# Performance work log

Hardware: AMD Instinct MI355X
Metric: run time of the kernel (lower is better)

## Reference

```python
"""Two-layer hybrid decoder trunk with parallel head groups (Hymba-style) and adaLN conditioning.

Each layer:
  mixer sub-layer : h = RMSNorm(x)*(1+scale)+shift ; p = h @ W_in (one combined projection whose
                    columns are partitioned among three head groups)
                    A: chunked causal spatial gating unit (gMLP), 4 heads x 64
                    B: Griffin recurrent block (causal conv4 + RG-LRU), 6 blocks x 64
                    C: RWKV-7 time mixing (data-dependent decay, generalized delta-rule state), 6 heads x 64
                    y = concat(A,B,C) @ W_out ; x = x + gate * y
  channel sub-layer: h = RMSNorm(x)*(1+scale)+shift ; x = x + gate * ConvGLU-FFN(h)
Final RMSNorm.
Inputs : x (BATCH, SEQ, D_MODEL) f32, c (BATCH, D_MODEL) f32, per-layer weights stacked on a DEPTH axis.
Output : (BATCH, SEQ, D_MODEL).
"""
import jax, jax.numpy as jnp
from jax import lax

D_MODEL = 1024
BATCH = 8
SEQ = 4096
DEPTH = 2

HEAD_DIM = 64
D_A = D_MODEL // 4
D_B = 3 * D_MODEL // 8
D_C = 3 * D_MODEL // 8
D_MIX = D_A + D_B + D_C
N_HEADS_A = D_A // HEAD_DIM
N_BLOCKS_B = D_B // HEAD_DIM
N_HEADS_C = D_C // HEAD_DIM
CHUNK = 128
CONV_B = 4
LRU_C = 8.0
LORA_W = 64
LORA_A = 64
LORA_G = 128
D_FF = 2816
CONV_FF = 3
N_MOD = 6
EPS = 1e-6
LN_EPS = 1e-5
GN_EPS = 64e-5
P_A = 2 * D_A
P_B = 2 * D_B
P_C = 3 * D_C + LORA_W + LORA_A + LORA_G
P_IN = P_A + P_B + P_C


def rms_norm(x, g):
    xf = x.astype(jnp.float32)
    y = xf * lax.rsqrt(jnp.mean(xf * xf, axis=-1, keepdims=True) + EPS)
    return (y * g.astype(jnp.float32)).astype(x.dtype)


def causal_dwconv(x, w, b):
    k_w = w.shape[0]
    s = x.shape[1]
    xp = jnp.pad(x, ((0, 0), (k_w - 1, 0), (0, 0)))
    y = b + w[0] * xp[:, 0:s]
    for j in range(1, k_w):
        y = y + w[j] * xp[:, j:j + s]
    return y


def token_shift(x):
    return jnp.pad(x[:, :-1], ((0, 0), (1, 0), (0, 0)))


def chunked_sgu(p, ln_g, ln_b, w_s, b_s):
    z = jax.nn.gelu(p)
    u, v = jnp.split(z, 2, axis=-1)
    vf = v.astype(jnp.float32)
    mu = jnp.mean(vf, axis=-1, keepdims=True)
    var = jnp.mean(jnp.square(vf - mu), axis=-1, keepdims=True)
    v = ((vf - mu) * lax.rsqrt(var + LN_EPS) * ln_g.astype(jnp.float32) + ln_b.astype(jnp.float32)).astype(p.dtype)
    bn, s, _ = v.shape
    v = v.reshape(bn, s // CHUNK, CHUNK, N_HEADS_A, HEAD_DIM)
    mask = jnp.tril(jnp.ones((CHUNK, CHUNK), dtype=bool))
    w = jnp.where(mask, w_s, 0.0)
    mixed = jnp.einsum('hts,bnshd->bnthd', w, v) + b_s.T[None, None, :, :, None]
    return u * mixed.reshape(bn, s, D_A)


def rg_lru_block(p, conv_w, conv_b, w_ra, b_ra, w_ix, b_ix, lam):
    xr, yg = jnp.split(p, 2, axis=-1)
    xr = causal_dwconv(xr, conv_w, conv_b)
    bn, s, _ = xr.shape
    xh = xr.reshape(bn, s, N_BLOCKS_B, HEAD_DIM)
    r = jax.nn.sigmoid(jnp.einsum('bshi,hij->bshj', xh, w_ra).reshape(bn, s, D_B) + b_ra)
    i = jax.nn.sigmoid(jnp.einsum('bshi,hij->bshj', xh, w_ix).reshape(bn, s, D_B) + b_ix)
    log_a = (-LRU_C * r.astype(jnp.float32)) * jax.nn.softplus(-lam.astype(jnp.float32))
    a = jnp.exp(log_a)
    bterm = jnp.sqrt(-jnp.expm1(2.0 * log_a)) * (i * xr).astype(jnp.float32)

    def combine(left, right):
        a1, b1 = left
        a2, b2 = right
        return a1 * a2, a2 * b1 + b2

    _, h = lax.associative_scan(combine, (a, bterm), axis=1)
    return jax.nn.gelu(yg) * h.astype(p.dtype)


def rwkv7_time_mix(p, mu, w0, w2, a0, a2, g2, k_k, k_a, r_k, ln_w, ln_b):
    p = p + (token_shift(p) - p) * mu
    r, k, v, xw, xa, xg = jnp.split(
        p, [D_C, 2 * D_C, 3 * D_C, 3 * D_C + LORA_W, 3 * D_C + LORA_W + LORA_A], axis=-1)
    w = -jax.nn.softplus(-(w0 + jnp.tanh(xw) @ w2)) - 0.5
    decay = jnp.exp(-jnp.exp(w.astype(jnp.float32)))
    a = jax.nn.sigmoid(a0 + xa @ a2)
    g = jax.nn.sigmoid(xg) @ g2
    bn, s, _ = r.shape

    def heads(t):
        return t.astype(jnp.float32).reshape(bn, s, N_HEADS_C, HEAD_DIM)

    kk = heads(k * k_k)
    kk = kk * lax.rsqrt(jnp.maximum(jnp.sum(kk * kk, axis=-1, keepdims=True), 1e-24))
    k = k * (1.0 + (a - 1.0) * k_a)
    rh, kh, vh, wh, ah = heads(r), heads(k), heads(v), heads(decay), heads(a)

    def step(state, inp):
        r_t, w_t, k_t, v_t, kk_t, a_t = inp
        sa = jnp.einsum('bhvk,bhk->bhv', state, kk_t)
        state = (state * w_t[:, :, None, :]
                 - sa[..., :, None] * (kk_t * a_t)[..., None, :]
                 + v_t[..., :, None] * k_t[..., None, :])
        return state, jnp.einsum('bhvk,bhk->bhv', state, r_t)

    seq_first = [jnp.moveaxis(t, 1, 0) for t in (rh, wh, kh, vh, kk, ah)]
    state0 = jnp.zeros((bn, N_HEADS_C, HEAD_DIM, HEAD_DIM), jnp.float32)
    _, out = lax.scan(step, state0, tuple(seq_first))
    out = jnp.moveaxis(out, 0, 1)
    mean = jnp.mean(out, axis=-1, keepdims=True)
    var = jnp.mean(jnp.square(out - mean), axis=-1, keepdims=True)
    out = ((out - mean) * lax.rsqrt(var + GN_EPS) * ln_w.astype(jnp.float32).reshape(N_HEADS_C, HEAD_DIM)
           + ln_b.astype(jnp.float32).reshape(N_HEADS_C, HEAD_DIM))
    bonus = jnp.sum(rh * kh * r_k.astype(jnp.float32), axis=-1, keepdims=True) * vh
    out = (out + bonus).reshape(bn, s, D_C).astype(p.dtype)
    return out * g


def conv_glu_ffn(h, w_up, conv_w, conv_b, w_down):
    gate, val = jnp.split(h @ w_up, 2, axis=-1)
    gate = causal_dwconv(gate, conv_w, conv_b)
    return (jax.nn.silu(gate) * val) @ w_down


def setup_inputs(seed: int = 0) -> dict:
    key = jax.random.key(seed)
    ks = jax.random.split(key, 40)
    f32 = jnp.float32
    nrm = lambda k, shape, s: jax.random.normal(k, shape, f32) * s
    L = DEPTH
    u_a = jax.random.uniform(ks[15], (L, D_B), f32, 0.9, 0.999)
    s_a = u_a ** (1.0 / LRU_C)
    return {
        "x": nrm(ks[0], (BATCH, SEQ, D_MODEL), 1.0),
        "c": nrm(ks[1], (BATCH, D_MODEL), 1.0),
        "w_mod": nrm(ks[2], (L, D_MODEL, N_MOD * D_MODEL), 0.5 * D_MODEL ** -0.5),
        "b_mod": nrm(ks[3], (L, N_MOD * D_MODEL), 0.02),
        "norm_mix": 1.0 + nrm(ks[4], (L, D_MODEL), 0.02),
        "w_in": nrm(ks[5], (L, D_MODEL, P_IN), D_MODEL ** -0.5),
        "w_out": nrm(ks[6], (L, D_MIX, D_MODEL), D_MIX ** -0.5),
        "sgu_ln_g": 1.0 + nrm(ks[7], (L, D_A), 0.02),
        "sgu_ln_b": nrm(ks[8], (L, D_A), 0.02),
        "sgu_w": nrm(ks[9], (L, N_HEADS_A, CHUNK, CHUNK), 0.05),
        "sgu_b": 1.0 + nrm(ks[10], (L, N_HEADS_A, CHUNK), 0.02),
        "lru_conv_w": nrm(ks[11], (L, CONV_B, D_B), CONV_B ** -0.5),
        "lru_conv_b": nrm(ks[12], (L, D_B), 0.02),
        "lru_w_a": nrm(ks[13], (L, N_BLOCKS_B, HEAD_DIM, HEAD_DIM), HEAD_DIM ** -0.5),
        "lru_b_a": nrm(ks[14], (L, D_B), 0.02),
        "lru_w_x": nrm(ks[16], (L, N_BLOCKS_B, HEAD_DIM, HEAD_DIM), HEAD_DIM ** -0.5),
        "lru_b_x": nrm(ks[17], (L, D_B), 0.02),
        "lru_lambda": jnp.log(s_a) - jnp.log1p(-s_a),
        "rwkv_mu": jax.random.uniform(ks[18], (L, P_C), f32, 0.0, 1.0),
        "rwkv_w0": jax.random.uniform(ks[19], (L, D_C), f32, -6.0, -1.0),
        "rwkv_w2": nrm(ks[20], (L, LORA_W, D_C), 0.5 * LORA_W ** -0.5),
        "rwkv_a0": nrm(ks[21], (L, D_C), 0.1),
        "rwkv_a2": nrm(ks[22], (L, LORA_A, D_C), 0.5 * LORA_A ** -0.5),
        "rwkv_g2": nrm(ks[23], (L, LORA_G, D_C), LORA_G ** -0.5),
        "rwkv_k_k": 0.85 + nrm(ks[24], (L, D_C), 0.02),
        "rwkv_k_a": 1.0 + nrm(ks[25], (L, D_C), 0.02),
        "rwkv_r_k": nrm(ks[26], (L, N_HEADS_C, HEAD_DIM), 0.1),
        "rwkv_ln_w": 1.0 + nrm(ks[27], (L, D_C), 0.02),
        "rwkv_ln_b": nrm(ks[28], (L, D_C), 0.02),
        "norm_ffn": 1.0 + nrm(ks[29], (L, D_MODEL), 0.02),
        "ffn_w_up": nrm(ks[30], (L, D_MODEL, 2 * D_FF), D_MODEL ** -0.5),
        "ffn_conv_w": nrm(ks[31], (L, CONV_FF, D_FF), CONV_FF ** -0.5),
        "ffn_conv_b": nrm(ks[32], (L, D_FF), 0.02),
        "ffn_w_down": nrm(ks[33], (L, D_FF, D_MODEL), D_FF ** -0.5),
        "norm_final": 1.0 + nrm(ks[34], (D_MODEL,), 0.02),
    }


def reference(x, c, w_mod, b_mod, norm_mix, w_in, w_out,
              sgu_ln_g, sgu_ln_b, sgu_w, sgu_b,
              lru_conv_w, lru_conv_b, lru_w_a, lru_b_a, lru_w_x, lru_b_x, lru_lambda,
              rwkv_mu, rwkv_w0, rwkv_w2, rwkv_a0, rwkv_a2, rwkv_g2, rwkv_k_k, rwkv_k_a,
              rwkv_r_k, rwkv_ln_w, rwkv_ln_b,
              norm_ffn, ffn_w_up, ffn_conv_w, ffn_conv_b, ffn_w_down, norm_final):
    c_act = jax.nn.silu(c)
    for l in range(DEPTH):
        mod = c_act @ w_mod[l] + b_mod[l]
        sh1, sc1, gt1, sh2, sc2, gt2 = [m[:, None, :] for m in jnp.split(mod, N_MOD, axis=-1)]
        h = rms_norm(x, norm_mix[l]) * (1.0 + sc1) + sh1
        p = h @ w_in[l]
        p_a, p_b, p_c = jnp.split(p, [P_A, P_A + P_B], axis=-1)
        y_a = chunked_sgu(p_a, sgu_ln_g[l], sgu_ln_b[l], sgu_w[l], sgu_b[l])
        y_b = rg_lru_block(p_b, lru_conv_w[l], lru_conv_b[l], lru_w_a[l], lru_b_a[l],
                           lru_w_x[l], lru_b_x[l], lru_lambda[l])
        y_c = rwkv7_time_mix(p_c, rwkv_mu[l], rwkv_w0[l], rwkv_w2[l], rwkv_a0[l], rwkv_a2[l],
                             rwkv_g2[l], rwkv_k_k[l], rwkv_k_a[l], rwkv_r_k[l],
                             rwkv_ln_w[l], rwkv_ln_b[l])
        y = jnp.concatenate([y_a, y_b, y_c], axis=-1) @ w_out[l]
        x = x + gt1 * y
        h = rms_norm(x, norm_ffn[l]) * (1.0 + sc2) + sh2
        x = x + gt2 * conv_glu_ffn(h, ffn_w_up[l], ffn_conv_w[l], ffn_conv_b[l], ffn_w_down[l])
    return rms_norm(x, norm_final)
```

## Files before the change

### kernel.hip

```cpp
#include <hip/hip_runtime.h>
#include <hip/hip_cooperative_groups.h>
#include <cstdio>
#include <cstdint>
namespace pg8 {
#define PG8_LAS __attribute__((address_space(3)))
typedef unsigned short bf16_t;
typedef short bf16x8 __attribute__((ext_vector_type(8)));
typedef float f32x4 __attribute__((ext_vector_type(4)));
typedef unsigned u32x4 __attribute__((ext_vector_type(4)));
constexpr int BM = 256, BK = 64, HALF = 128, HTB = HALF * BK * 2  , STAGE_BYTES = 8 * HTB, NXCD = 8, WGM = 8;

__host__ __device__ __forceinline__ int lds_byte(int r, int c) { const int st = (r >> 4) * 2 + (c >> 5), rr = r & 15, cc = c & 31, ob = rr * 64 + cc * 2; return st * 1024 + (ob ^ (((ob >> 9) & 1) << 5)); }
__host__ __device__ __forceinline__ void stage_rc(int b, int& R, int& C) { const int st = b / 1024, sb = b % 1024, swz = sb ^ (((sb >> 9) & 1) << 5); R = (st >> 1) * 16 + swz / 64; C = (st & 1) * 32 + (swz % 64) / 2; }
__host__ __device__ __forceinline__ int perm32(int rho) { const int n = rho >> 4, i = rho & 15; return 8 * (i >> 2) + 4 * n + (i & 3); }

struct Unit { int pm, pn; };
struct Gemm { const bf16_t* A; const bf16_t* Bt; int M, N, K; };

struct StaticOrder {
    int nM, nN, nwg, G, c;
    __host__ __device__ void init(int M, int N, int G_, int c_) { nM = M / BM; nN = N / BM; nwg = nM * nN; G = G_; c = c_; }
    __host__ __device__ bool next(int i, Unit& u) const {
        const long L = (long)i * G + c; if (L >= nwg) return false;
        int wgid = (int)L; { const int q = nwg / NXCD, r = nwg % NXCD, xcd = wgid % NXCD, off = wgid / NXCD; wgid = (xcd < r ? xcd * (q + 1) : r * (q + 1) + (xcd - r) * q) + off; }
        const int nig = WGM * nN, gid = wgid / nig, fm = gid * WGM, gsz = (nM - fm) < WGM ? (nM - fm) : WGM;
        u.pm = fm + ((wgid % nig) % gsz); u.pn = (wgid % nig) / gsz; return true;
    }
    __device__ __forceinline__ void a_ready(const Unit&) const {}
    __device__ __forceinline__ void done(const Unit&) const {}
};

__device__ __forceinline__ unsigned cvt_pk_bf16(float lo, float hi) { unsigned r; asm volatile("v_cvt_pk_bf16_f32 %0, %1, %2" : "=v"(r) : "v"(lo), "v"(hi)); return r; }
typedef float f32x2 __attribute__((ext_vector_type(2)));
__device__ __forceinline__ f32x2 gelu_pk(f32x2 v) {
    const f32x2 av = __builtin_elementwise_abs(v), d = av * 0.2316418882f + 1.0f;
    f32x2 t; t.x = __builtin_amdgcn_rcpf(d.x); t.y = __builtin_amdgcn_rcpf(d.y);
    f32x2 q = t * 0.5307027145f + (-0.7265760135f); q = q * t + 0.7107068705f; q = q * t + (-0.142248368f); q = q * t + 0.127414796f; q = q * t;
    const f32x2 s = (v * v) * (-0.72134752044f);
    f32x2 e; e.x = __builtin_amdgcn_exp2f(s.x); e.y = __builtin_amdgcn_exp2f(s.y);
    const f32x2 m = v * (q * e), r = v - m;
    f32x2 o; o.x = v.x < 0.f ? m.x : r.x; o.y = v.y < 0.f ? m.y : r.y; return o;
}

template <int ACT  > struct EpiBf16 {
    static constexpr bool PERM = true, AFTER_DRAIN = false; static_assert(ACT == 0 || ACT == 1, "EpiBf16: ACT is 0 (none) or 1 (gelu_pk)");
    bf16_t* O; int ldc; const float* bias; int split_cols; size_t split_stride; float scale0;
    __device__ __forceinline__ void operator()(const f32x4 (&acc)[2][2][4][2], const Unit& u, int wr, int wc, int fr, int fq) const {
        const int row0 = u.pm * BM + wr * 64 + fr; int colt = u.pn * BM; bf16_t* base = O;
        float sc = 1.f; if (split_cols) { const int t = colt / split_cols; base += (size_t)t * split_stride; colt -= t * split_cols; if (t == 0) sc = scale0; }
        const int col0 = colt + wc * 32 + 8 * fq, bcol0 = u.pn * BM + wc * 32 + 8 * fq;
        f32x4 bv[2][2];
#pragma unroll
        for (int bj = 0; bj < 2; ++bj)
#pragma unroll
            for (int n = 0; n < 2; ++n) bv[bj][n] = bias ? *(const f32x4*)(bias + bcol0 + bj * HALF + 4 * n) : (f32x4){0.f, 0.f, 0.f, 0.f};
#pragma unroll
        for (int ai = 0; ai < 2; ++ai)
#pragma unroll
            for (int m = 0; m < 4; ++m) { bf16_t* rowp = base + (size_t)(row0 + ai * HALF + m * 16) * ldc + col0;
#pragma unroll
                for (int bj = 0; bj < 2; ++bj) { f32x4 v0 = acc[ai][bj][m][0] + bv[bj][0], v1 = acc[ai][bj][m][1] + bv[bj][1];
                    if (ACT == 1) { f32x2 a = gelu_pk((f32x2){v0[0], v0[1]}), b = gelu_pk((f32x2){v0[2], v0[3]}), c = gelu_pk((f32x2){v1[0], v1[1]}), d = gelu_pk((f32x2){v1[2], v1[3]});
                        v0 = (f32x4){a.x, a.y, b.x, b.y}; v1 = (f32x4){c.x, c.y, d.x, d.y}; }
                    v0 = v0 * sc; v1 = v1 * sc; u32x4 w; w.x = cvt_pk_bf16(v0[0], v0[1]); w.y = cvt_pk_bf16(v0[2], v0[3]); w.z = cvt_pk_bf16(v1[0], v1[1]); w.w = cvt_pk_bf16(v1[2], v1[3]);
                    *(u32x4*)(rowp + bj * HALF) = w; } }
    }
};

typedef unsigned u32x2v __attribute__((ext_vector_type(2)));

struct EpiRes {
    static constexpr bool PERM = false, AFTER_DRAIN = false;
    const float* base; float* out; int ldc; const float* gate; int gate_ld; int rows_per_batch;
    __device__ __forceinline__ void operator()(const f32x4 (&acc)[2][2][4][2], const Unit& u, int wr, int wc, int fr, int fq) const {
        const int row0 = u.pm * BM + wr * 64 + fr, col0 = u.pn * BM + wc * 32 + 4 * fq;
        const float* gp = gate + (size_t)((u.pm * BM) / rows_per_batch) * gate_ld + col0;
        f32x4 gv[2][2];
#pragma unroll
        for (int bj = 0; bj < 2; ++bj)
#pragma unroll
            for (int n = 0; n < 2; ++n) gv[bj][n] = *(const f32x4*)(gp + bj * HALF + n * 16);
        f32x4 pre[3][2][2];
#define ER_LOAD(slot, g_) do { const size_t off_ = (size_t)(row0 + ((g_) >> 2) * HALF + ((g_) & 3) * 16) * ldc + col0; _Pragma("unroll") for (int bj = 0; bj < 2; ++bj) _Pragma("unroll") for (int n = 0; n < 2; ++n) pre[slot][bj][n] = *(const f32x4*)(base + off_ + bj * HALF + n * 16); } while (0)
        ER_LOAD(0, 0); ER_LOAD(1, 1);
#pragma unroll
        for (int g = 0; g < 8; ++g) { const int ai = g >> 2, m = g & 3; const size_t off = (size_t)(row0 + ai * HALF + m * 16) * ldc + col0;
            if (g + 2 < 8) ER_LOAD((g + 2) % 3, g + 2);
#pragma unroll
            for (int bj = 0; bj < 2; ++bj)
#pragma unroll
                for (int n = 0; n < 2; ++n) *(f32x4*)(out + off + bj * HALF + n * 16) = pre[g % 3][bj][n] + gv[bj][n] * acc[ai][bj][m][n]; }
#undef ER_LOAD
    }
};
struct EpiGV {
    static constexpr bool PERM = true, AFTER_DRAIN = false;
    bf16_t* G; bf16_t* V; int ldc;
    __device__ __forceinline__ void operator()(const f32x4 (&acc)[2][2][4][2], const Unit& u, int wr, int wc, int fr, int fq) const {
        const int row0 = u.pm * BM + wr * 64 + fr, col0 = u.pn * HALF + wc * 32 + 8 * fq;
#pragma unroll
        for (int ai = 0; ai < 2; ++ai)
#pragma unroll
            for (int m = 0; m < 4; ++m) { const size_t off = (size_t)(row0 + ai * HALF + m * 16) * ldc + col0;
#pragma unroll
                for (int bj = 0; bj < 2; ++bj) { const f32x4 v0 = acc[ai][bj][m][0], v1 = acc[ai][bj][m][1];
                    u32x4 w; w.x = cvt_pk_bf16(v0[0], v0[1]); w.y = cvt_pk_bf16(v0[2], v0[3]); w.z = cvt_pk_bf16(v1[0], v1[1]); w.w = cvt_pk_bf16(v1[2], v1[3]);
                    *(u32x4*)((bj ? V : G) + off) = w; } }
    }
};

__device__ __forceinline__ float xrow16_sum(float x) {
    auto s = __builtin_amdgcn_permlane16_swap(__float_as_uint(x), __float_as_uint(x), false, false);
    x = __uint_as_float(s[0]) + __uint_as_float(s[1]);
    auto t = __builtin_amdgcn_permlane32_swap(__float_as_uint(x), __float_as_uint(x), false, false);
    return __uint_as_float(t[0]) + __uint_as_float(t[1]);
}
__device__ __forceinline__ void load_rstd8(const float* SS, int row0, int fq, float inv_n, float eps, float (&rstd)[8]) {
    f32x4 p[8];
#pragma unroll
    for (int g = 0; g < 8; ++g) p[g] = *(const f32x4*)(SS + (size_t)(row0 + (g >> 2) * HALF + (g & 3) * 16) * 16 + 4 * fq);
#pragma unroll
    for (int g = 0; g < 8; ++g) rstd[g] = __builtin_amdgcn_rsqf(xrow16_sum((p[g][0] + p[g][1]) + (p[g][2] + p[g][3])) * inv_n + eps);
}
struct EpiResNorm {
    static constexpr bool PERM = false, AFTER_DRAIN = false;
    const float* base; float* out; int ldc; const float* gate; int gate_ld; int rows_per_batch; bf16_t* XS; const float* gamma; const float* sc; float* SS;
    __device__ __forceinline__ void operator()(const f32x4 (&acc)[2][2][4][2], const Unit& u, int wr, int wc, int fr, int fq) const {
        const int row0 = u.pm * BM + wr * 64 + fr, col0 = u.pn * BM + wc * 32 + 4 * fq;
        const int b = (u.pm * BM) / rows_per_batch;
        const float* gp = gate + (size_t)b * gate_ld + col0; const float* sp = sc + (size_t)b * gate_ld + col0;
        f32x4 gv[2][2], gs[2][2];
#pragma unroll
        for (int bj = 0; bj < 2; ++bj)
#pragma unroll
            for (int n = 0; n < 2; ++n) { gv[bj][n] = *(const f32x4*)(gp + bj * HALF + n * 16); gs[bj][n] = *(const f32x4*)(gamma + col0 + bj * HALF + n * 16) * (*(const f32x4*)(sp + bj * HALF + n * 16) + 1.f); }
        f32x4 pre[3][2][2];
#define ER_LOAD(slot, g_) do { const size_t off_ = (size_t)(row0 + ((g_) >> 2) * HALF + ((g_) & 3) * 16) * ldc + col0; _Pragma("unroll") for (int bj = 0; bj < 2; ++bj) _Pragma("unroll") for (int n = 0; n < 2; ++n) pre[slot][bj][n] = *(const f32x4*)(base + off_ + bj * HALF + n * 16); } while (0)
        ER_LOAD(0, 0); ER_LOAD(1, 1);
#pragma unroll
        for (int g = 0; g < 8; ++g) { const int ai = g >> 2, m = g & 3; const size_t off = (size_t)(row0 + ai * HALF + m * 16) * ldc + col0;
            if (g + 2 < 8) ER_LOAD((g + 2) % 3, g + 2);
            float ssq = 0.f;
#pragma unroll
            for (int bj = 0; bj < 2; ++bj)
#pragma unroll
                for (int n = 0; n < 2; ++n) { const f32x4 o = pre[g % 3][bj][n] + gv[bj][n] * acc[ai][bj][m][n];
                    *(f32x4*)(out + off + bj * HALF + n * 16) = o;
                    const f32x4 xs = o * gs[bj][n]; u32x2v w; w.x = cvt_pk_bf16(xs[0], xs[1]); w.y = cvt_pk_bf16(xs[2], xs[3]);
                    *(u32x2v*)(XS + off + bj * HALF + n * 16) = w;
                    ssq += (o[0] * o[0] + o[1] * o[1]) + (o[2] * o[2] + o[3] * o[3]); }
            ssq = xrow16_sum(ssq);
            if (fq == 0) SS[(size_t)(row0 + ai * HALF + m * 16) * 16 + 4 * u.pn + wc] = ssq; }
#undef ER_LOAD
    }
};
struct EpiBf16N {
    static constexpr bool PERM = true, AFTER_DRAIN = false;
    bf16_t* O; int ldc; const float* SS; const float* SW; int sw_ld; int rows_per_batch;
    __device__ __forceinline__ void operator()(const f32x4 (&acc)[2][2][4][2], const Unit& u, int wr, int wc, int fr, int fq) const {
        const int row0 = u.pm * BM + wr * 64 + fr, col0 = u.pn * BM + wc * 32 + 8 * fq;
        float rstd[8]; load_rstd8(SS, row0, fq, 1.f / 1024.f, 1e-6f, rstd);
        const float* swp = SW + (size_t)((u.pm * BM) / rows_per_batch) * sw_ld + col0;
        f32x4 sw[2][2];
#pragma unroll
        for (int bj = 0; bj < 2; ++bj)
#pragma unroll
            for (int n = 0; n < 2; ++n) sw[bj][n] = *(const f32x4*)(swp + bj * HALF + 4 * n);
#pragma unroll
        for (int ai = 0; ai < 2; ++ai)
#pragma unroll
            for (int m = 0; m < 4; ++m) { bf16_t* rowp = O + (size_t)(row0 + ai * HALF + m * 16) * ldc + col0; const float rs = rstd[ai * 4 + m];
#pragma unroll
                for (int bj = 0; bj < 2; ++bj) { const f32x4 v0 = acc[ai][bj][m][0] * rs + sw[bj][0], v1 = acc[ai][bj][m][1] * rs + sw[bj][1];
                    u32x4 w; w.x = cvt_pk_bf16(v0[0], v0[1]); w.y = cvt_pk_bf16(v0[2], v0[3]); w.z = cvt_pk_bf16(v1[0], v1[1]); w.w = cvt_pk_bf16(v1[2], v1[3]);
                    *(u32x4*)(rowp + bj * HALF) = w; } }
    }
};

template <int CTRL> __device__ __forceinline__ float dpp_keep(float old, float src) {
    return __builtin_bit_cast(float, __builtin_amdgcn_update_dpp(__builtin_bit_cast(int, old), __builtin_bit_cast(int, src), CTRL, 0xf, 0xf, false)); }
template <int CTRL> __device__ __forceinline__ float dpp_mov(float src) { return __builtin_bit_cast(float, __builtin_amdgcn_mov_dpp(__builtin_bit_cast(int, src), CTRL, 0xf, 0xf, true)); }
struct EpiGLU {
    static constexpr bool PERM = true, AFTER_DRAIN = false;
    bf16_t* H; int ldc; const float* cw; const float* cb; float* TG; float* HG; float* HV; PG8_LAS float* tail;
    const float* SS; const float* SW; int sw_ld; int rows_per_batch;
    __device__ __forceinline__ void operator()(const f32x4 (&acc)[2][2][4][2], const Unit& u, int wr, int wc, int fr, int fq) const {
        asm volatile("" : "+v"(fr), "+v"(fq));
        const int row0 = u.pm * BM + wr * 64 + fr, cl = wc * 32 + 8 * fq, col0 = u.pn * HALF + cl;
        f32x4 (&ac)[2][2][4][2] = const_cast<f32x4 (&)[2][2][4][2]>(acc);
        { float rstd[8]; load_rstd8(SS, row0, fq, 1.f / 1024.f, 1e-6f, rstd);
          const float* swp = SW + (size_t)((u.pm * BM) / rows_per_batch) * sw_ld + u.pn * BM + cl;
#pragma unroll
          for (int bj = 0; bj < 2; ++bj)
#pragma unroll
              for (int n = 0; n < 2; ++n) { const f32x4 swv = *(const f32x4*)(swp + bj * HALF + 4 * n);
#pragma unroll
                  for (int ai = 0; ai < 2; ++ai)
#pragma unroll
                      for (int m = 0; m < 4; ++m) ac[ai][bj][m][n] = ac[ai][bj][m][n] * rstd[ai * 4 + m] + swv; } }
#define GN(ai_, m_, n_) (acc[ai_][0][m_][n_])
#define VN(ai_, m_, n_) (acc[ai_][1][m_][n_])
        if (fr >= 14) {
#pragma unroll
            for (int ai = 0; ai < 2; ++ai)
#pragma unroll
                for (int n = 0; n < 2; ++n) *(PG8_LAS f32x4*)(tail + ((ai * 2 + wr) * 2 + (fr - 14)) * 128 + cl + 4 * n) = GN(ai, 3, n);
            if (wr == 1) {
#pragma unroll
                for (int n = 0; n < 2; ++n) *(f32x4*)(TG + ((size_t)u.pm * 2 + (fr - 14)) * ldc + col0 + 4 * n) = GN(1, 3, n);
            }
        }
        if (wr == 0 && fr < 2) {
#pragma unroll
            for (int n = 0; n < 2; ++n) { *(f32x4*)(HG + ((size_t)u.pm * 2 + fr) * ldc + col0 + 4 * n) = GN(0, 0, n); *(f32x4*)(HV + ((size_t)u.pm * 2 + fr) * ldc + col0 + 4 * n) = VN(0, 0, n); }
        }
        f32x4 w0[2], w1[2], w2[2], b0[2];
#pragma unroll
        for (int n = 0; n < 2; ++n) { w0[n] = *(const f32x4*)(cw + col0 + 4 * n); w1[n] = *(const f32x4*)(cw + ldc + col0 + 4 * n); w2[n] = *(const f32x4*)(cw + 2 * ldc + col0 + 4 * n); b0[n] = *(const f32x4*)(cb + col0 + 4 * n); }
        asm volatile("s_waitcnt lgkmcnt(0)" ::: "memory"); __builtin_amdgcn_s_barrier(); asm volatile("" ::: "memory");
#pragma unroll
        for (int ai = 0; ai < 2; ++ai) {
            f32x4 t0[2], t1[2];
            const bool have = (wr == 1) || (ai == 1);
            const int sa = (wr == 1) ? ai : 0, sw = (wr == 1) ? 0 : 1;
#pragma unroll
            for (int n = 0; n < 2; ++n) {
                t0[n] = have ? *(const PG8_LAS f32x4*)(tail + ((sa * 2 + sw) * 2 + 0) * 128 + cl + 4 * n) : (f32x4){0.f, 0.f, 0.f, 0.f};
                t1[n] = have ? *(const PG8_LAS f32x4*)(tail + ((sa * 2 + sw) * 2 + 1) * 128 + cl + 4 * n) : (f32x4){0.f, 0.f, 0.f, 0.f}; }
#pragma unroll
            for (int m = 0; m < 4; ++m) {
                u32x4 wout;
#pragma unroll
                for (int n = 0; n < 2; ++n) {
                    f32x4 hv; const f32x4 gcur = GN(ai, m, n), vcur = VN(ai, m, n); const f32x4 gprev = m > 0 ? GN(ai, (m > 0 ? m - 1 : 0), n) : gcur;
#pragma unroll
                    for (int i = 0; i < 4; ++i) {
                        const float g0 = gcur[i];
                        float p1, p2;
                        if (m == 0) { p1 = t1[n][i]; p2 = (fr == 0) ? t0[n][i] : t1[n][i]; }
                        else { const float pv = gprev[i]; p1 = dpp_mov<0x121>(pv); p2 = dpp_mov<0x122>(pv); }
                        const float g1 = dpp_keep<0x111>(p1, g0), g2 = dpp_keep<0x112>(p2, g0);
                        const float gc = b0[n][i] + w0[n][i] * g2 + w1[n][i] * g1 + w2[n][i] * g0;
                        hv[i] = gc * __builtin_amdgcn_rcpf(1.f + __builtin_amdgcn_exp2f(-1.4426950408889634f * gc)) * vcur[i];
                    }
                    if (n == 0) { wout.x = cvt_pk_bf16(hv[0], hv[1]); wout.y = cvt_pk_bf16(hv[2], hv[3]); } else { wout.z = cvt_pk_bf16(hv[0], hv[1]); wout.w = cvt_pk_bf16(hv[2], hv[3]); }
                }
                *(u32x4*)(H + (size_t)(row0 + ai * HALF + m * 16) * ldc + col0) = wout;
            }
        }
#undef GN
#undef VN
    }
};
template <class Epi, class Sched, bool ALIGN_EPI = false, bool SP2 = false>
__device__ __forceinline__ void gemm_phase(PG8_LAS unsigned char* lds, const Gemm g, const Sched& S, const Epi& E) {
    int tid_ = threadIdx.x; asm volatile("" : "+v"(tid_));
    const int tid = tid_, wid = __builtin_amdgcn_readfirstlane(tid >> 6), lane = tid & 63, wr = wid >> 2, wc = wid & 3, fr = lane & 15, fq = lane >> 4;
    const int K = g.K, nt = K / BK;
    unsigned voffA[2], voffB[2];
#pragma unroll
    for (int i = 0; i < 2; ++i) { int R, C; stage_rc(tid * 16 + i * 8192, R, C); const int Rb = Epi::PERM ? ((R & ~31) + perm32(R & 31)) : R;
        voffA[i] = (unsigned)(R * K + C) * 2u; voffB[i] = (unsigned)(Rb * K + C) * 2u; }
    const size_t kstep = (size_t)(BK * 2);
    const size_t hstep = (size_t)HALF * K * 2;
    const size_t tstep = 2 * hstep;
    const unsigned ldsw = (unsigned)wid * 1024u;
    const int aoff = lds_byte(wr * 64 + fr, fq * 8), boff = lds_byte(wc * 32 + fr, fq * 8);
#define PG8_SA(b, h) (((b) * 2 + (h)) * HTB)
#define PG8_SB(b, h) ((4 + (b) * 2 + (h)) * HTB)
#define PG8_STAGE(bufoff, gbase, voff) do { _Pragma("unroll") for (int _i = 0; _i < 2; ++_i) \
        __builtin_amdgcn_global_load_lds((const unsigned*)((const char*)(gbase) + (voff)[_i]), (PG8_LAS unsigned*)(lds + (bufoff) + ldsw + _i * 8192), 16, 0, 0); } while (0)
#define PG8_LDA(dst, b, h) do { _Pragma("unroll") for (int m = 0; m < 4; ++m) _Pragma("unroll") for (int k = 0; k < 2; ++k) dst[m][k] = *(const PG8_LAS bf16x8*)(lds + PG8_SA(b, h) + aoff + m * 2048 + k * 1024); } while (0)
#define PG8_LDB(dst, b, h) do { _Pragma("unroll") for (int n = 0; n < 2; ++n) _Pragma("unroll") for (int k = 0; k < 2; ++k) dst[n][k] = *(const PG8_LAS bf16x8*)(lds + PG8_SB(b, h) + boff + n * 2048 + k * 1024); } while (0)
#define PG8_MMA(ai, bj, At, Bt) do { __builtin_amdgcn_s_setprio(1); _Pragma("unroll") for (int m = 0; m < 4; ++m) _Pragma("unroll") for (int n = 0; n < 2; ++n) _Pragma("unroll") for (int k = 0; k < 2; ++k) \
        acc[ai][bj][m][n] = __builtin_amdgcn_mfma_f32_16x16x32_bf16(Bt[n][k], At[m][k], acc[ai][bj][m][n], 0, 0, 0); __builtin_amdgcn_s_setprio(0); } while (0)
#define PG8_WAIT_V(n) asm volatile("s_waitcnt vmcnt(" #n ")" ::: "memory")
#define PG8_WAIT_L(n) asm volatile("s_waitcnt lgkmcnt(" #n ")" ::: "memory")
#define PG8_BAR __builtin_amdgcn_s_barrier()
#define PG8_SCHED __builtin_amdgcn_sched_barrier(0)
    Unit cur, nxt; int ui = 0;
    if (!S.next(0, cur)) return;
    f32x4 acc[2][2][4][2];
#pragma unroll
    for (int a = 0; a < 2; ++a)
#pragma unroll
        for (int b = 0; b < 2; ++b)
#pragma unroll
            for (int m = 0; m < 4; ++m)
#pragma unroll
                for (int n = 0; n < 2; ++n) acc[a][b][m][n] = (f32x4){0.f, 0.f, 0.f, 0.f};
    bf16x8 At[4][2], B0[2][2], B1[2][2];
    const char* cA = (const char*)g.A + (size_t)cur.pm * tstep; const char* cB = (const char*)g.Bt + (size_t)cur.pn * tstep;
    S.a_ready(cur);
    if constexpr (SP2) {
        PG8_STAGE(PG8_SB(0, 0), cB, voffB); PG8_STAGE(PG8_SB(0, 1), cB + hstep, voffB); PG8_STAGE(PG8_SA(0, 0), cA, voffA); PG8_STAGE(PG8_SA(0, 1), cA + hstep, voffA);
        if (wr == 1) PG8_BAR;
        PG8_WAIT_V(2); PG8_BAR;
        PG8_STAGE(PG8_SB(1, 0), cB + kstep, voffB); PG8_STAGE(PG8_SA(1, 0), cA + kstep, voffA); PG8_STAGE(PG8_SB(1, 1), cB + hstep + kstep, voffB);
        PG8_WAIT_V(6); PG8_BAR;
    } else {
        PG8_STAGE(PG8_SB(0, 0), cB, voffB); PG8_STAGE(PG8_SA(0, 0), cA, voffA); PG8_STAGE(PG8_SB(0, 1), cB + hstep, voffB); PG8_STAGE(PG8_SA(0, 1), cA + hstep, voffA);
        if (wr == 1) PG8_BAR;
        PG8_WAIT_V(4); PG8_BAR;
        PG8_STAGE(PG8_SB(1, 0), cB + kstep, voffB); PG8_STAGE(PG8_SA(1, 0), cA + kstep, voffA); PG8_STAGE(PG8_SB(1, 1), cB + hstep + kstep, voffB);
        PG8_WAIT_V(6); PG8_BAR;
    }
    for (;;) {
        const bool has_next = S.next(ui + 1, nxt);
        const char* nA = has_next ? (const char*)g.A + (size_t)nxt.pm * tstep : cA; const char* nB = has_next ? (const char*)g.Bt + (size_t)nxt.pn * tstep : cB;
        for (int t = 0; t < nt; t += 2) {
            const bool last = (t == nt - 2);
            const char* a1 = cA + (size_t)(t + 1) * kstep;
            const char* a2 = last ? nA : cA + (size_t)(t + 2) * kstep; const char* b2 = last ? nB : cB + (size_t)(t + 2) * kstep;
            const char* a3 = a2 + kstep; const char* b3 = b2 + kstep;
            if (last && has_next) S.a_ready(nxt);
            if constexpr (SP2) {
            PG8_LDB(B0, 0, 0); PG8_LDB(B1, 0, 1); PG8_SCHED; PG8_LDA(At, 0, 0); PG8_STAGE(PG8_SA(1, 1), a1 + hstep, voffA);
            PG8_WAIT_V(8); PG8_WAIT_L(0); PG8_BAR; PG8_MMA(0, 0, At, B0); PG8_MMA(0, 1, At, B1); PG8_BAR; PG8_SCHED;
            PG8_LDA(At, 0, 1); PG8_STAGE(PG8_SB(0, 0), b2, voffB); PG8_STAGE(PG8_SB(0, 1), b2 + hstep, voffB); PG8_STAGE(PG8_SA(0, 0), a2, voffA);
            PG8_WAIT_V(8); PG8_WAIT_L(0); PG8_BAR; PG8_MMA(1, 0, At, B0); PG8_MMA(1, 1, At, B1); PG8_BAR; PG8_SCHED;
            PG8_LDB(B0, 1, 0); PG8_LDB(B1, 1, 1); PG8_SCHED; PG8_LDA(At, 1, 0); PG8_STAGE(PG8_SA(0, 1), a2 + hstep, voffA);
            PG8_WAIT_V(8); PG8_WAIT_L(0); PG8_BAR; PG8_MMA(0, 0, At, B0); PG8_MMA(0, 1, At, B1); PG8_BAR; PG8_SCHED;
            PG8_LDA(At, 1, 1); PG8_STAGE(PG8_SB(1, 0), b3, voffB); PG8_STAGE(PG8_SB(1, 1), b3 + hstep, voffB); PG8_STAGE(PG8_SA(1, 0), a3, voffA);
            PG8_WAIT_V(8); PG8_WAIT_L(0); PG8_BAR; PG8_MMA(1, 0, At, B0); PG8_MMA(1, 1, At, B1); PG8_BAR; PG8_SCHED;
            } else {
            PG8_LDB(B0, 0, 0); PG8_SCHED; PG8_LDA(At, 0, 0); PG8_STAGE(PG8_SA(1, 1), a1 + hstep, voffA);
            PG8_WAIT_L(8); PG8_BAR; PG8_WAIT_L(0); PG8_MMA(0, 0, At, B0); PG8_BAR; PG8_SCHED;
            PG8_LDB(B1, 0, 1); PG8_STAGE(PG8_SB(0, 0), b2, voffB);
            PG8_BAR; PG8_WAIT_L(0); PG8_MMA(0, 1, At, B1); PG8_BAR;
            PG8_LDA(At, 0, 1); PG8_STAGE(PG8_SA(0, 0), a2, voffA);
            PG8_BAR; PG8_WAIT_L(0); PG8_MMA(1, 0, At, B0); PG8_BAR; PG8_SCHED;
            PG8_STAGE(PG8_SB(0, 1), b2 + hstep, voffB);
            PG8_WAIT_V(6); PG8_BAR; PG8_MMA(1, 1, At, B1); PG8_BAR;
            PG8_LDB(B0, 1, 0); PG8_SCHED; PG8_LDA(At, 1, 0); PG8_STAGE(PG8_SA(0, 1), a2 + hstep, voffA);
            PG8_WAIT_L(8); PG8_BAR; PG8_WAIT_L(0); PG8_MMA(0, 0, At, B0); PG8_BAR; PG8_SCHED;
            PG8_LDB(B1, 1, 1); PG8_STAGE(PG8_SB(1, 0), b3, voffB);
            PG8_BAR; PG8_WAIT_L(0); PG8_MMA(0, 1, At, B1); PG8_BAR;
            PG8_LDA(At, 1, 1); PG8_STAGE(PG8_SA(1, 0), a3, voffA);
            PG8_BAR; PG8_WAIT_L(0); PG8_MMA(1, 0, At, B0); PG8_BAR; PG8_SCHED;
            PG8_STAGE(PG8_SB(1, 1), b3 + hstep, voffB);
            PG8_WAIT_V(6); PG8_BAR; PG8_MMA(1, 1, At, B1); PG8_BAR;
            }
        }
        if constexpr (ALIGN_EPI) { if (wr == 0) PG8_BAR; }
        if constexpr (!Epi::AFTER_DRAIN) { E(acc, cur, wr, wc, fr, fq); S.done(cur); }
        if (!has_next) break;
#pragma unroll
        for (int a = 0; a < 2; ++a)
#pragma unroll
            for (int b = 0; b < 2; ++b)
#pragma unroll
                for (int m = 0; m < 4; ++m)
#pragma unroll
                    for (int n = 0; n < 2; ++n) acc[a][b][m][n] = (f32x4){0.f, 0.f, 0.f, 0.f};
        cur = nxt; cA = nA; cB = nB; ++ui;
        if constexpr (ALIGN_EPI) { if (wr == 1) PG8_BAR; }
    }
    PG8_WAIT_V(0);
    if constexpr (!ALIGN_EPI) { if (wr == 0) PG8_BAR; }
    PG8_BAR;
    if constexpr (Epi::AFTER_DRAIN) { E.fused(acc, cur, wr, wc, fr, fq, lds, wid, lane); S.done(cur); }
#undef PG8_SA
#undef PG8_SB
#undef PG8_STAGE
#undef PG8_LDA
#undef PG8_LDB
#undef PG8_MMA
#undef PG8_WAIT_V
#undef PG8_WAIT_L
#undef PG8_BAR
#undef PG8_SCHED
}
}

namespace cg = cooperative_groups;
#ifndef MK_MODE
#define MK_MODE 2
#endif
constexpr int NWAVES = 8;

constexpr int NB = 8, SEQ = 4096, DM = 1024, NL = 2;
constexpr int M = NB * SEQ;
constexpr int PIN = 2688, PINP = 2816;
constexpr int DFF = 2816, DUP = 2 * DFF;
constexpr int DA = 256, DB = 384, DC = 384;
constexpr int NMOD = 6 * DM;
constexpr int PC_OFF = 1280;
constexpr int NPHASE = 22;

constexpr size_t MiB = 1u << 20;
constexpr size_t WS_CTL = 0, CTL_ZERO_BYTES = 64 * 1024;
constexpr size_t WS_SMALL = 1 * MiB;
constexpr size_t SM_SGUW = 0, SM_LRUWA = 256 * 1024, SM_LRUWX = 352 * 1024, SM_RW2 = 448 * 1024, SM_RA2 = 544 * 1024, SM_RG2 = 640 * 1024;
constexpr size_t WS_MOD = 2 * MiB;
constexpr size_t WS_LRUS = 3 * MiB;
constexpr size_t WS_WIN = 4 * MiB, WS_WOUT = 15 * MiB, WS_WUP = 19 * MiB, WS_WDN = 41 * MiB;
constexpr size_t WS_SS = 57 * MiB, WS_SW1 = 60 * MiB, WS_SW2 = 61 * MiB;
constexpr size_t WS_HY = 64 * MiB;
constexpr size_t WS_P = 128 * MiB;
constexpr size_t WS_UV = 304 * MiB;
constexpr size_t WS_R = 304 * MiB, WS_K = 328 * MiB, WS_V = 352 * MiB, WS_KK = 376 * MiB, WS_BV = 400 * MiB;
constexpr size_t WS_WD = 424 * MiB;
constexpr size_t WS_Q2 = 472 * MiB;
constexpr size_t WS_TG = 496 * MiB, WS_HG = 500 * MiB, WS_HV = 504 * MiB;
constexpr size_t WS_END = 512 * MiB;
static_assert(WS_Q2 + (size_t)M * 384 * 2 <= WS_END && WS_UV + (size_t)M * DFF * 2 <= WS_END && WS_P + (size_t)M * PINP * 2 <= WS_UV, "d_ws map");
static_assert(WS_WDN + (size_t)NL * DM * DFF * 2 <= WS_HY && WS_WIN + (size_t)NL * PINP * DM * 2 <= WS_WOUT && WS_WUP + (size_t)NL * DUP * DM * 2 <= WS_WDN, "weights map");
constexpr int CW_BAR = 1024;

constexpr int RING_BYTES = 131072;
constexpr int LDSCTL_OFF = RING_BYTES, MISC_OFF = LDSCTL_OFF + 320;
constexpr int TAIL_OFF = 132096;
constexpr int LDS_BYTES = 147456;

#define GAS __attribute__((address_space(1)))
#define LAS __attribute__((address_space(3)))
typedef unsigned short bf16;
typedef float f32x4 __attribute__((ext_vector_type(4)));
typedef float f32x2 __attribute__((ext_vector_type(2)));
typedef float f32x16 __attribute__((ext_vector_type(16)));
typedef short bf16x8 __attribute__((ext_vector_type(8)));
typedef unsigned u32x2 __attribute__((ext_vector_type(2)));
typedef unsigned u32x4 __attribute__((ext_vector_type(4)));
typedef GAS unsigned gu32;
#define RLX_AGENT __ATOMIC_RELAXED, __HIP_MEMORY_SCOPE_AGENT

__device__ __forceinline__ float bflo(unsigned w) { return __builtin_bit_cast(float, w << 16); }
__device__ __forceinline__ float bfhi(unsigned w) { return __builtin_bit_cast(float, w & 0xffff0000u); }
__device__ __forceinline__ float bf1(bf16 u) { return __builtin_bit_cast(float, (unsigned)u << 16); }
__device__ __forceinline__ unsigned pk2(float lo, float hi) { return pg8::cvt_pk_bf16(lo, hi); }
__device__ __forceinline__ bf16 f2bf(float f) { return (bf16)(pg8::cvt_pk_bf16(f, f) & 0xffffu); }
__device__ __forceinline__ f32x4 unpack4(u32x2 w) { return (f32x4){bflo(w.x), bfhi(w.x), bflo(w.y), bfhi(w.y)}; }
__device__ __forceinline__ u32x2 pack4(f32x4 v) { u32x2 w; w.x = pk2(v[0], v[1]); w.y = pk2(v[2], v[3]); return w; }

__device__ __forceinline__ float fexp(float x) { return __builtin_amdgcn_exp2f(x * 1.4426950408889634f); }
__device__ __forceinline__ float flog(float x) { return __builtin_amdgcn_logf(x) * 0.6931471805599453f; }
__device__ __forceinline__ float fsigmoid(float x) { return __builtin_amdgcn_rcpf(1.f + fexp(-x)); }
__device__ __forceinline__ float fgelu(float x) { const float y = 1.5957691216f * x * (1.f + 0.044715f * x * x); return x * fsigmoid(y); }
__device__ __forceinline__ float fsilu(float x) { return x * fsigmoid(x); }
__device__ __forceinline__ float fsoftplus(float x) { return fmaxf(x, 0.f) + flog(1.f + fexp(-fabsf(x))); }
__device__ __forceinline__ float fsoftplus_acc(float x) { return fmaxf(x, 0.f) + log1pf(expf(-fabsf(x))); }
__device__ __forceinline__ float ftanh(float x) { return 1.f - 2.f * __builtin_amdgcn_rcpf(1.f + fexp(2.f * x)); }
__device__ __forceinline__ float fnegexpm1(float x) {
    const float ser = -x * (1.f + x * (0.5f + x * (0.16666667f + x * (0.041666668f + x * (0.008333334f + x * 0.0013888889f)))));
    return x > -0.25f ? ser : 1.f - fexp(x);
}
__device__ __forceinline__ int opaque_tid() { int t = threadIdx.x; asm volatile("" : "+v"(t)); return t; }
template <int CTRL> __device__ __forceinline__ float dppf(float x) { return __builtin_bit_cast(float, __builtin_amdgcn_mov_dpp(__builtin_bit_cast(int, x), CTRL, 0xf, 0xf, true)); }
__device__ __forceinline__ float red16(float p) { p += dppf<0xB1>(p); p += dppf<0x4E>(p); p += dppf<0x141>(p); p += dppf<0x128>(p); return p; }
__device__ __forceinline__ float wave_sum(float v) { return pg8::xrow16_sum(red16(v)); }
#define XB_TMO      128
#define XB_XCNT(j)  (256  + 64 * (j))
#define XB_XSUB(j)  (1280 + 64 * (j))
#define XB_XGEN(j)  (2304 + 64 * (j))
#define XB_TOP      3328
#define XB_TOPGEN   3392
#define XCD_BAR_WORDS 3456
#define XB_SPIN_CAP (1u << 18)

__device__ __forceinline__ unsigned xb_ld(unsigned* p)              { return __hip_atomic_load(p, __ATOMIC_RELAXED, __HIP_MEMORY_SCOPE_AGENT); }
__device__ __forceinline__ unsigned xb_add(unsigned* p, unsigned v) { return __hip_atomic_fetch_add(p, v, __ATOMIC_RELAXED, __HIP_MEMORY_SCOPE_AGENT); }
__device__ __forceinline__ unsigned xb_xcc_id() { return (unsigned)__builtin_amdgcn_s_getreg((3 << 11) | 20) & 0xFu; }
#define XB_SPIN(cond, bar) do { unsigned _sp = 0; while (cond) { __builtin_amdgcn_s_sleep(1); \
    if ((++_sp & 255u) == 0u) { if (xb_ld(&(bar)[XB_TMO])) break; if (_sp > XB_SPIN_CAP) { atomicAdd(&(bar)[XB_TMO], 1u); break; } } } } while (0)

struct XcdBarrier {
    unsigned* bar; unsigned x;
    volatile LAS unsigned* st;
};

__device__ __forceinline__ XcdBarrier xcd_barrier_post(unsigned* bar, volatile LAS unsigned* st) {
    XcdBarrier b; b.bar = bar; b.x = xb_xcc_id(); b.st = st;
    if (threadIdx.x == 0) (void)xb_add(&bar[XB_XCNT(b.x)], 1u);
    return b;
}
__device__ __forceinline__ void xcd_barrier_complete(unsigned* bar, unsigned x, unsigned& nloc, unsigned& nx) {
    const unsigned G = gridDim.x * gridDim.y * gridDim.z;
    unsigned sum, cnt, mine, sp = 0u;
    for (;;) {
        sum = 0u; cnt = 0u; mine = 0u;
#pragma unroll
        for (unsigned j = 0; j < 16; ++j) { const unsigned c = xb_ld(&bar[XB_XCNT(j)]); sum += c; cnt += (c > 0u) ? 1u : 0u; mine = (j == x) ? c : mine; }
        if (sum == G) break;
        __builtin_amdgcn_s_sleep(1);
        if ((++sp & 255u) == 0u) { if (xb_ld(&bar[XB_TMO])) break; if (sp > XB_SPIN_CAP) { atomicAdd(&bar[XB_TMO], 1u); break; } }
    }
    nloc = mine > 0u ? mine : 1u; nx = cnt > 0u ? cnt : 1u;
}

__device__ __forceinline__ void xcd_barrier(const XcdBarrier& b) {
    asm volatile("s_waitcnt vmcnt(0)" ::: "memory");
    __syncthreads();
    if (threadIdx.x == 0) {
        unsigned* bar = b.bar;
        __builtin_amdgcn_s_waitcnt(0);
        unsigned nloc = b.st[0], nx = b.st[1];
        if (nloc == 0u) { xcd_barrier_complete(bar, b.x, nloc, nx); b.st[0] = nloc; b.st[1] = nx; }
        const unsigned old = xb_add(&bar[XB_XSUB(b.x)], 1u);
        const unsigned gen = old / nloc;
        if (old + 1u == (gen + 1u) * nloc) {
            __builtin_amdgcn_fence(__ATOMIC_RELEASE, "agent");
            asm volatile("s_waitcnt vmcnt(0)" ::: "memory");
            const unsigned og = xb_add(&bar[XB_TOP], 1u);
            const unsigned tg = og / nx;
            if (og + 1u == (tg + 1u) * nx) xb_add(&bar[XB_TOPGEN], 1u);
            else XB_SPIN(xb_ld(&bar[XB_TOPGEN]) == tg, bar);
            __builtin_amdgcn_fence(__ATOMIC_ACQUIRE, "agent");
            xb_add(&bar[XB_XGEN(b.x)], 1u);
            asm volatile("s_waitcnt vmcnt(0)" ::: "memory");
        } else {
            XB_SPIN(xb_ld(&bar[XB_XGEN(b.x)]) == gen, bar);
            __builtin_amdgcn_fence(__ATOMIC_ACQUIRE, "agent");
            asm volatile("s_waitcnt vmcnt(0)" ::: "memory");
        }
    }
    __syncthreads();
}

struct Frame {
    LAS unsigned char* lds;
    volatile LAS unsigned* MISC;
    gu32* ctl;
    int wave, vcu, G;
    const float *x, *c, *w_mod, *b_mod, *norm_mix, *w_in, *w_out, *sgu_ln_g, *sgu_ln_b, *sgu_w, *sgu_b, *lru_conv_w, *lru_conv_b, *lru_w_a, *lru_b_a, *lru_w_x, *lru_b_x, *lru_lambda,
        *rwkv_mu, *rwkv_w0, *rwkv_w2, *rwkv_a0, *rwkv_a2, *rwkv_g2, *rwkv_k_k, *rwkv_k_a, *rwkv_r_k, *rwkv_ln_w, *rwkv_ln_b, *norm_ffn, *ffn_w_up, *ffn_conv_w, *ffn_conv_b, *ffn_w_down, *norm_final;
    float* out;
    bf16 *SGUW, *LRUWA, *LRUWX, *RW2, *RA2, *RG2;
    float *MOD, *LRUSA, *LRUSH;
    bf16 *WIN, *WOUT, *WUP, *WDN;
    bf16 *HY, *P, *UG, *UV, *R, *K, *V, *KK, *BV, *Q2;
    float *O, *WD;
    float *TG, *HG, *HV;
    float *SS, *SW1, *SW2;
};

__device__ __forceinline__ void p0_transpose_item(const float* W, int K, int N, bf16* WT, int k0, int n0, int drow0, LAS float* scr, int lane) {
#pragma unroll 8
    for (int i = 0; i < 32; ++i) { const int kk = 2 * i + (lane >> 5); scr[kk * 33 + (lane & 31)] = W[(size_t)(k0 + kk) * N + n0 + (lane & 31)]; }
    asm volatile("s_waitcnt lgkmcnt(0)" ::: "memory");
    const int c = lane & 7;
#pragma unroll
    for (int j = 0; j < 4; ++j) { const int n = (lane >> 3) + 8 * j; const LAS float* s = scr + (8 * c) * 33 + n;
        u32x4 o; o.x = pk2(s[0 * 33], s[1 * 33]); o.y = pk2(s[2 * 33], s[3 * 33]); o.z = pk2(s[4 * 33], s[5 * 33]); o.w = pk2(s[6 * 33], s[7 * 33]);
        *(u32x4*)(WT + (size_t)(drow0 + n) * K + k0 + 8 * c) = o; }
    asm volatile("s_waitcnt lgkmcnt(0)" ::: "memory");
}
__device__ __forceinline__ void p0_prologue(Frame& F) {
    const int tid = opaque_tid(), lane = tid & 63, wave = F.wave;
    const int gw = F.vcu * NWAVES + wave, NGW = F.G * NWAVES;
    const int gt = F.vcu * (NWAVES * 64) + tid, NGT = F.G * NWAVES * 64;
    if (F.vcu < 192) {
        LAS float* cact = (LAS float*)(F.lds + 73728);
        LAS float* red = (LAS float*)(F.lds + 106496);
        for (int i = tid; i < NB * DM; i += NWAVES * 64) { const float cv = F.c[i]; cact[i] = cv * fsigmoid(cv); }
        __syncthreads();
        const int l = F.vcu / 96, n0 = (F.vcu % 96) * 64;
        const float* wm = F.w_mod + ((size_t)l * DM + 128 * wave) * NMOD + n0 + lane;
        float acc[NB];
#pragma unroll
        for (int b = 0; b < NB; ++b) acc[b] = 0.f;
        for (int k4 = 0; k4 < 128; k4 += 4) {
            const float w0 = wm[(size_t)(k4 + 0) * NMOD], w1 = wm[(size_t)(k4 + 1) * NMOD], w2 = wm[(size_t)(k4 + 2) * NMOD], w3 = wm[(size_t)(k4 + 3) * NMOD];
#pragma unroll
            for (int b = 0; b < NB; ++b) { const f32x4 cv = *(const LAS f32x4*)(cact + b * DM + 128 * wave + k4); acc[b] += cv[0] * w0 + cv[1] * w1 + cv[2] * w2 + cv[3] * w3; }
        }
#pragma unroll
        for (int b = 0; b < NB; ++b) red[(wave * NB + b) * 64 + lane] = acc[b];
        __syncthreads();
        { const int b = tid >> 6, col = tid & 63; float s = F.b_mod[l * NMOD + n0 + col];
#pragma unroll
          for (int w = 0; w < NWAVES; ++w) s += red[(w * NB + b) * 64 + col];
          F.MOD[(size_t)(l * NB + b) * NMOD + n0 + col] = s; }
        __syncthreads();
    }
    {
        LAS float* scr = (LAS float*)(F.lds + wave * 9216);
        constexpr int I_IN = (DM / 64) * (PIN / 32), I_OUT = (DM / 64) * (DM / 32), I_UP = (DM / 64) * (DUP / 32), I_DN = (DFF / 64) * (DM / 32);
        constexpr int PER_L = I_IN + I_OUT + I_UP + I_DN;
        for (int it = gw; it < NL * PER_L; it += NGW) {
            const int l = it / PER_L; int r = it % PER_L;
            if (r < I_IN) { const int nblk = PIN / 32, kb = r / nblk, nb = r % nblk; p0_transpose_item(F.w_in + (size_t)l * DM * PIN, DM, PIN, F.WIN + (size_t)l * PINP * DM, 64 * kb, 32 * nb, 32 * nb, scr, lane); continue; } r -= I_IN;
            if (r < I_OUT) { const int nblk = DM / 32, kb = r / nblk, nb = r % nblk; p0_transpose_item(F.w_out + (size_t)l * DM * DM, DM, DM, F.WOUT + (size_t)l * DM * DM, 64 * kb, 32 * nb, 32 * nb, scr, lane); continue; } r -= I_OUT;
            if (r < I_UP) { const int nblk = DUP / 32, kb = r / nblk, nb = r % nblk; const int n0 = 32 * nb, isv = n0 >= DFF ? 1 : 0, j = n0 - isv * DFF, drow = (j / 128) * 256 + isv * 128 + (j % 128);
                p0_transpose_item(F.ffn_w_up + (size_t)l * DM * DUP, DM, DUP, F.WUP + (size_t)l * DUP * DM, 64 * kb, n0, drow, scr, lane); continue; } r -= I_UP;
            { const int nblk = DM / 32, kb = r / nblk, nb = r % nblk; p0_transpose_item(F.ffn_w_down + (size_t)l * DFF * DM, DFF, DM, F.WDN + (size_t)l * DM * DFF, 64 * kb, 32 * nb, 32 * nb, scr, lane); }
        }
        for (int i = gt; i < NL * (PINP - PIN) * DM / 8; i += NGT) { const int l = i / ((PINP - PIN) * DM / 8), o = i % ((PINP - PIN) * DM / 8);
            *(u32x4*)(F.WIN + (size_t)l * PINP * DM + (size_t)PIN * DM + (size_t)o * 8) = (u32x4){0u, 0u, 0u, 0u}; }
    }
    for (int i = gt; i < NL * 4 * 128 * 128; i += NGT) { const int s = i & 127, t = (i >> 7) & 127; F.SGUW[i] = s <= t ? f2bf(F.sgu_w[i]) : (bf16)0; }
    for (int i = gt; i < NL * 6 * 64 * 64; i += NGT) { const int ii = i & 63, j = (i >> 6) & 63, lh = i >> 12;
        F.LRUWA[i] = f2bf(F.lru_w_a[(size_t)lh * 4096 + ii * 64 + j]); F.LRUWX[i] = f2bf(F.lru_w_x[(size_t)lh * 4096 + ii * 64 + j]); }
    for (int i = gt; i < NL * 384 * 64; i += NGT) { const int k = i & 63, n = (i >> 6) % 384, l = i / (384 * 64);
        F.RW2[i] = f2bf(F.rwkv_w2[(size_t)l * 64 * 384 + k * 384 + n]); F.RA2[i] = f2bf(F.rwkv_a2[(size_t)l * 64 * 384 + k * 384 + n]); }
    for (int i = gt; i < NL * 384 * 128; i += NGT) { const int k = i & 127, n = (i >> 7) % 384, l = i / (384 * 128);
        F.RG2[i] = f2bf(F.rwkv_g2[(size_t)l * 128 * 384 + k * 384 + n]); }
}

__device__ __forceinline__ void norm_mod_phase(Frame& F, const float* X, const float* gamma, const float* mod_l, int sh_idx, int sc_idx, bf16* H) {
    const int gw = F.vcu * NWAVES + F.wave, NGW = F.G * NWAVES, lane = opaque_tid() & 63;
    f32x4 g[4], nx[4];
#pragma unroll
    for (int j = 0; j < 4; ++j) g[j] = *(const f32x4*)(gamma + 4 * (lane + 64 * j));
    if (gw < M) {
#pragma unroll
        for (int j = 0; j < 4; ++j) nx[j] = ((const f32x4*)(X + (size_t)gw * DM) + lane)[64 * j];
    }
    for (int m = gw; m < M; m += NGW) {
        f32x4 v[4]; float s = 0.f;
#pragma unroll
        for (int j = 0; j < 4; ++j) { v[j] = nx[j]; s += (v[j][0] * v[j][0] + v[j][1] * v[j][1]) + (v[j][2] * v[j][2] + v[j][3] * v[j][3]); }
        if (m + NGW < M) {
#pragma unroll
            for (int j = 0; j < 4; ++j) nx[j] = ((const f32x4*)(X + (size_t)(m + NGW) * DM) + lane)[64 * j];
        }
        const float* mb = mod_l + (size_t)(m >> 12) * NMOD;
        f32x4 sc[4], sh[4];
#pragma unroll
        for (int j = 0; j < 4; ++j) { const int c = 4 * (lane + 64 * j); sc[j] = *(const f32x4*)(mb + sc_idx * DM + c); sh[j] = *(const f32x4*)(mb + sh_idx * DM + c); }
        const float rstd = __builtin_amdgcn_rsqf(wave_sum(s) * (1.f / DM) + 1e-6f);
        u32x2* o8 = (u32x2*)(H + (size_t)m * DM) + lane;
#pragma unroll
        for (int j = 0; j < 4; ++j) { const f32x4 y = (v[j] * rstd) * g[j] * (sc[j] + 1.f) + sh[j]; o8[64 * j] = pack4(y); }
    }
}
__device__ __forceinline__ void final_norm_phase(Frame& F, float* X, const float* gamma) {
    const int gw = F.vcu * NWAVES + F.wave, NGW = F.G * NWAVES, lane = opaque_tid() & 63;
    f32x4 g[4], nx[4];
#pragma unroll
    for (int j = 0; j < 4; ++j) g[j] = *(const f32x4*)(gamma + 4 * (lane + 64 * j));
    if (gw < M) {
#pragma unroll
        for (int j = 0; j < 4; ++j) nx[j] = ((const f32x4*)(X + (size_t)gw * DM) + lane)[64 * j];
    }
    for (int m = gw; m < M; m += NGW) {
        f32x4 v[4]; float s = 0.f;
#pragma unroll
        for (int j = 0; j < 4; ++j) { v[j] = nx[j]; s += (v[j][0] * v[j][0] + v[j][1] * v[j][1]) + (v[j][2] * v[j][2] + v[j][3] * v[j][3]); }
        if (m + NGW < M) {
#pragma unroll
            for (int j = 0; j < 4; ++j) nx[j] = ((const f32x4*)(X + (size_t)(m + NGW) * DM) + lane)[64 * j];
        }
        const float rstd = __builtin_amdgcn_rsqf(wave_sum(s) * (1.f / DM) + 1e-6f);
        f32x4* xr = (f32x4*)(X + (size_t)m * DM) + lane;
#pragma unroll
        for (int j = 0; j < 4; ++j) xr[64 * j] = (v[j] * rstd) * g[j];
    }
}

__device__ __forceinline__ void norm0_phase(Frame& F, const float* X, const float* gamma, const float* mod_l, int sc_idx, bf16* XS) {
    const int gw = F.vcu * NWAVES + F.wave, NGW = F.G * NWAVES, lane = opaque_tid() & 63;
    f32x4 g[4], nx[4];
#pragma unroll
    for (int j = 0; j < 4; ++j) g[j] = *(const f32x4*)(gamma + 4 * (lane + 64 * j));
    if (gw < M) {
#pragma unroll
        for (int j = 0; j < 4; ++j) nx[j] = ((const f32x4*)(X + (size_t)gw * DM) + lane)[64 * j];
    }
    for (int m = gw; m < M; m += NGW) {
        f32x4 v[4]; float s = 0.f;
#pragma unroll
        for (int j = 0; j < 4; ++j) { v[j] = nx[j]; s += (v[j][0] * v[j][0] + v[j][1] * v[j][1]) + (v[j][2] * v[j][2] + v[j][3] * v[j][3]); }
        if (m + NGW < M) {
#pragma unroll
            for (int j = 0; j < 4; ++j) nx[j] = ((const f32x4*)(X + (size_t)(m + NGW) * DM) + lane)[64 * j];
        }
        const float* mb = mod_l + (size_t)(m >> 12) * NMOD + sc_idx * DM;
        f32x4 sc[4];
#pragma unroll
        for (int j = 0; j < 4; ++j) sc[j] = *(const f32x4*)(mb + 4 * (lane + 64 * j));
        const float tot = wave_sum(s);
        u32x2* o8 = (u32x2*)(XS + (size_t)m * DM) + lane;
#pragma unroll
        for (int j = 0; j < 4; ++j) o8[64 * j] = pack4(v[j] * g[j] * (sc[j] + 1.f));
        if (lane < 4) *(f32x4*)(F.SS + (size_t)m * 16 + 4 * lane) = (f32x4){lane == 0 ? tot : 0.f, 0.f, 0.f, 0.f};
    }
}
__device__ __forceinline__ void sw_phase(Frame& F) {
    const int tid = opaque_tid(), lane = tid & 63;
    const int gw = F.vcu * NWAVES + F.wave, NGW = F.G * NWAVES;
    LAS float* shl = (LAS float*)F.lds;
    for (int i = tid; i < NL * 2 * NB * DM / 4; i += NWAVES * 64) { const int e = 4 * i, k = e & 1023, b = (e >> 10) & 7, wh = (e >> 13) & 1, l = e >> 14;
        *(LAS f32x4*)(shl + e) = *(const f32x4*)(F.MOD + (size_t)(l * NB + b) * NMOD + (wh ? 3 : 0) * DM + k); }
    __syncthreads();
    constexpr int NT = NL * (PINP + DUP);
    for (int t = gw; t < NT; t += NGW) {
        const int l = t / (PINP + DUP), r = t - l * (PINP + DUP), wh = r >= PINP ? 1 : 0, n = r - wh * PINP;
        const bf16* wrow = (wh ? F.WUP + ((size_t)l * DUP + n) * DM : F.WIN + ((size_t)l * PINP + n) * DM) + 16 * lane;
        const u32x4 wa = *(const u32x4*)(wrow), wb = *(const u32x4*)(wrow + 8);
        float w[16] = {bflo(wa.x), bfhi(wa.x), bflo(wa.y), bfhi(wa.y), bflo(wa.z), bfhi(wa.z), bflo(wa.w), bfhi(wa.w), bflo(wb.x), bfhi(wb.x), bflo(wb.y), bfhi(wb.y), bflo(wb.z), bfhi(wb.z), bflo(wb.w), bfhi(wb.w)};
        float res = 0.f;
#pragma unroll
        for (int b = 0; b < NB; ++b) { const LAS float* sp = shl + ((l * 2 + wh) * NB + b) * DM + 16 * lane; float a = 0.f;
#pragma unroll
            for (int j = 0; j < 4; ++j) { const f32x4 sv = *(const LAS f32x4*)(sp + 4 * j); a += (sv[0] * w[4 * j] + sv[1] * w[4 * j + 1]) + (sv[2] * w[4 * j + 2] + sv[3] * w[4 * j + 3]); }
            a = wave_sum(a); if (lane == b) res = a; }
        if (lane < NB) { float* dst = wh ? F.SW2 + ((size_t)(l * NB + lane)) * DUP + n : F.SW1 + ((size_t)(l * NB + lane)) * PINP + n; *dst = res; }
    }
    __syncthreads();
}

__device__ __forceinline__ void mix_chunk(Frame& F, const int l, const int ch) {
    const int wave = F.wave;
    const int n = ch & 31; const size_t r0 = (size_t)ch * 128;
    const bf16* P = F.P; bf16* Y = F.HY;
    LAS unsigned char* lds = F.lds;
#ifndef MK_MIXDUP
#define MK_MIXDUP 0
#endif
    for (int mrep = 0; mrep <= ((MK_MIXDUP) & 1); ++mrep) {
        if (mrep) __syncthreads();
        const int tid = opaque_tid(), lane = tid & 63, r = lane & 31, hh = lane >> 5;
        LAS bf16* VT = (LAS bf16*)lds;
        LAS f32x2* ST = (LAS f32x2*)(lds + 69632);
        const int t = tid & 127, q = __builtin_amdgcn_readfirstlane(tid >> 7);
        const bf16* src = P + (r0 + t) * PINP + 256 + 64 * q;
        float v[64]; float s = 0.f, ss = 0.f;
#pragma unroll
        for (int i = 0; i < 8; ++i) { const u32x4 w = *(const u32x4*)(src + 8 * i);
            const float e0 = fgelu(bflo(w.x)), e1 = fgelu(bfhi(w.x)), e2 = fgelu(bflo(w.y)), e3 = fgelu(bfhi(w.y)), e4 = fgelu(bflo(w.z)), e5 = fgelu(bfhi(w.z)), e6 = fgelu(bflo(w.w)), e7 = fgelu(bfhi(w.w));
            v[8 * i + 0] = e0; v[8 * i + 1] = e1; v[8 * i + 2] = e2; v[8 * i + 3] = e3; v[8 * i + 4] = e4; v[8 * i + 5] = e5; v[8 * i + 6] = e6; v[8 * i + 7] = e7;
            s += ((e0 + e1) + (e2 + e3)) + ((e4 + e5) + (e6 + e7)); ss += ((e0 * e0 + e1 * e1) + (e2 * e2 + e3 * e3)) + ((e4 * e4 + e5 * e5) + (e6 * e6 + e7 * e7)); }
        ST[q * 128 + t] = (f32x2){s, ss};
        __syncthreads();
        const f32x2 a0 = ST[t], a1 = ST[128 + t], a2 = ST[256 + t], a3 = ST[384 + t];
        const float mean = ((a0.x + a1.x) + (a2.x + a3.x)) * (1.f / 256.f), ex2 = ((a0.y + a1.y) + (a2.y + a3.y)) * (1.f / 256.f);
        const float rstd = __builtin_amdgcn_rsqf(fmaxf(ex2 - mean * mean, 0.f) + 1e-5f);
        const float* lg = F.sgu_ln_g + l * DA + 64 * q; const float* lb = F.sgu_ln_b + l * DA + 64 * q;
#pragma unroll
        for (int i = 0; i < 64; ++i) VT[(64 * q + i) * 136 + t] = f2bf((v[i] - mean) * rstd * lg[i] + lb[i]);
        __syncthreads();
        const int h = wave >> 1, dh = wave & 1;
        const bf16* Wg = F.SGUW + (size_t)(l * 4 + h) * 128 * 128;
        const LAS bf16* vrow = VT + (64 * h + 32 * dh + r) * 136 + 8 * hh;
#pragma unroll 1
        for (int tb = 0; tb < 4; ++tb) {
            f32x16 acc;
#pragma unroll
            for (int i = 0; i < 16; ++i) acc[i] = 0.f;
            const bf16* wrow = Wg + (size_t)(32 * tb + r) * 128 + 8 * hh;
#pragma unroll 2
            for (int ks = 0; ks < 2 * (tb + 1); ++ks) {
                const bf16x8 a = *(const LAS bf16x8*)(vrow + 16 * ks);
                const bf16x8 b = *(const bf16x8*)(wrow + 16 * ks);
                acc = __builtin_amdgcn_mfma_f32_32x32x16_bf16(a, b, acc, 0, 0, 0);
            }
            const int tt = 32 * tb + r; const size_t row = r0 + tt;
            const float bias = F.sgu_b[(l * 4 + h) * 128 + tt];
            u32x2 uq[4];
#pragma unroll
            for (int g = 0; g < 4; ++g) uq[g] = *(const u32x2*)(P + row * PINP + 64 * h + 32 * dh + 8 * g + 4 * hh);
#pragma unroll
            for (int g = 0; g < 4; ++g) { const int c4 = 64 * h + 32 * dh + 8 * g + 4 * hh;
                const f32x4 u = unpack4(uq[g]);
                f32x4 y; y[0] = fgelu(u[0]) * (acc[4 * g + 0] + bias); y[1] = fgelu(u[1]) * (acc[4 * g + 1] + bias); y[2] = fgelu(u[2]) * (acc[4 * g + 2] + bias); y[3] = fgelu(u[3]) * (acc[4 * g + 3] + bias);
                *(u32x2*)(Y + row * DM + c4) = pack4(y); }
        }
    }
    __syncthreads();
    for (int mrep = 0; mrep <= (((MK_MIXDUP) >> 1) & 1); ++mrep) {
        if (mrep) __syncthreads();
        const int tid = opaque_tid(), lane = tid & 63, r = lane & 31, hh = lane >> 5;
        LAS bf16* XC = (LAS bf16*)lds;
        LAS float* LA = (LAS float*)(lds + 25088);
        LAS float* BT = (LAS float*)(lds + 25088 + 49152);
        const int q = tid % 96, rs = tid / 96, c4 = 4 * q; const bool act = tid < DB;
        f32x4 cw0, cw1, cw2, cw3, cb, bra, bix, sp8;
        { cw0 = *(const f32x4*)(F.lru_conv_w + (l * 4 + 0) * DB + c4); cw1 = *(const f32x4*)(F.lru_conv_w + (l * 4 + 1) * DB + c4); cw2 = *(const f32x4*)(F.lru_conv_w + (l * 4 + 2) * DB + c4); cw3 = *(const f32x4*)(F.lru_conv_w + (l * 4 + 3) * DB + c4);
          cb = *(const f32x4*)(F.lru_conv_b + l * DB + c4); bra = *(const f32x4*)(F.lru_b_a + l * DB + c4); bix = *(const f32x4*)(F.lru_b_x + l * DB + c4);
          const f32x4 lam = *(const f32x4*)(F.lru_lambda + l * DB + c4);
#pragma unroll
          for (int e = 0; e < 4; ++e) sp8[e] = -8.f * fsoftplus_acc(-lam[e]); }
        float hst = 0.f, ca = 1.f;
        for (int tq = 0; tq < 4; ++tq) {
            if (act) {
                const bf16* src = P + (r0 + 32 * tq + 8 * rs) * PINP + 512 + c4;
                u32x2 raw[11];
                const bool hashalo = (n > 0) || (tq > 0) || (rs > 0);
#pragma unroll
                for (int i = 0; i < 11; ++i) raw[i] = (i >= 3 || hashalo) ? *(const u32x2*)(src + (ptrdiff_t)(i - 3) * PINP) : (u32x2){0u, 0u};
                f32x4 x3 = unpack4(raw[0]), x2 = unpack4(raw[1]), x1 = unpack4(raw[2]);
#pragma unroll
                for (int i = 0; i < 8; ++i) { const f32x4 x0 = unpack4(raw[3 + i]);
                    const f32x4 xc = cb + cw0 * x3 + cw1 * x2 + cw2 * x1 + cw3 * x0; x3 = x2; x2 = x1; x1 = x0;
                    *(LAS u32x2*)(XC + (8 * rs + i) * 392 + c4) = pack4(xc); }
            }
            __syncthreads();
            for (int k = 0; k < 3; ++k) {
                const int id = wave + 8 * k, mat = id / 12, hb = (id % 12) >> 1, jt = id & 1;
                const bf16* Wt = (mat ? F.LRUWX : F.LRUWA) + (size_t)((l * 6 + hb) * 64 + 32 * jt + r) * 64 + 8 * hh;
                const LAS bf16* xrow = XC + r * 392 + 64 * hb + 8 * hh;
                f32x16 acc;
#pragma unroll
                for (int i = 0; i < 16; ++i) acc[i] = 0.f;
#pragma unroll
                for (int ks = 0; ks < 4; ++ks) { const bf16x8 a = *(const LAS bf16x8*)(xrow + 16 * ks); const bf16x8 b = *(const bf16x8*)(Wt + 16 * ks);
                    acc = __builtin_amdgcn_mfma_f32_32x32x16_bf16(a, b, acc, 0, 0, 0); }
                LAS float* dst = (mat ? BT : LA) + 64 * hb + 32 * jt + r;
#pragma unroll
                for (int rg = 0; rg < 16; ++rg) dst[((rg & 3) + 8 * (rg >> 2) + 4 * hh) * DB] = acc[rg];
            }
            __syncthreads();
            if (act) {
#pragma unroll 2
                for (int i = 0; i < 8; ++i) { const int tl = rs + 4 * i;
                    const f32x4 rp = *(const LAS f32x4*)(LA + tl * DB + c4) + bra, ip = *(const LAS f32x4*)(BT + tl * DB + c4) + bix;
                    const f32x4 xc = unpack4(*(const LAS u32x2*)(XC + tl * 392 + c4));
                    f32x4 av, bv;
#pragma unroll
                    for (int e = 0; e < 4; ++e) { const float la = sp8[e] * fsigmoid(rp[e]); av[e] = fexp(la);
                        bv[e] = __builtin_amdgcn_sqrtf(fmaxf(fnegexpm1(2.f * la), 0.f)) * (fsigmoid(ip[e]) * xc[e]); }
                    *(LAS f32x4*)(LA + tl * DB + c4) = av; *(LAS f32x4*)(BT + tl * DB + c4) = bv; }
            }
            __syncthreads();
            if (act) {
#pragma unroll 8
                for (int i = 0; i < 32; ++i) { const float a = LA[i * DB + tid], bt = BT[i * DB + tid]; hst = a * hst + bt; ca *= a; LA[i * DB + tid] = hst; BT[i * DB + tid] = ca; }
            }
            __syncthreads();
            if (act) {
                u32x2 yg[8];
#pragma unroll
                for (int i = 0; i < 8; ++i) yg[i] = *(const u32x2*)(P + (r0 + 32 * tq + rs + 4 * i) * PINP + 896 + c4);
#pragma unroll
                for (int i = 0; i < 8; ++i) { const int tl = rs + 4 * i; const size_t row = r0 + 32 * tq + tl;
                    const f32x4 h4 = *(const LAS f32x4*)(LA + tl * DB + c4), ca4 = *(const LAS f32x4*)(BT + tl * DB + c4), y4 = unpack4(yg[i]);
                    f32x4 gl; gl[0] = fgelu(y4[0]); gl[1] = fgelu(y4[1]); gl[2] = fgelu(y4[2]); gl[3] = fgelu(y4[3]);
                    *(u32x2*)(Y + row * DM + 256 + c4) = pack4(gl * h4); *(u32x2*)(F.Q2 + row * DB + c4) = pack4(gl * ca4); }
            }
        }
        if (act) { F.LRUSA[(size_t)ch * DB + tid] = ca; F.LRUSH[(size_t)ch * DB + tid] = hst; }
    }
    __syncthreads();
    for (int mrep = 0; mrep <= (((MK_MIXDUP) >> 2) & 1); ++mrep) {
        if (mrep) __syncthreads();
        const int tid = opaque_tid(), lane = tid & 63, r = lane & 31, hh = lane >> 5;
        LAS bf16* TW = (LAS bf16*)lds;
        LAS bf16* XA = TW + 32 * 72;
        LAS bf16* SG = XA + 32 * 72;
        LAS float* LW = (LAS float*)(lds + 17920);
        LAS bf16* LAa = (LAS bf16*)(lds + 67072);
        LAS bf16* LG = (LAS bf16*)(lds + 91648);
        const float* mu = F.rwkv_mu + l * 1408;
        const int q = tid % 96, rs = tid / 96, n4 = 4 * q; const bool act3 = tid < 384;
        f32x4 p_mr, p_mk, p_mv, p_w0, p_a0, p_kk, p_ka;
        { p_mr = *(const f32x4*)(mu + n4); p_mk = *(const f32x4*)(mu + 384 + n4); p_mv = *(const f32x4*)(mu + 768 + n4);
          p_w0 = *(const f32x4*)(F.rwkv_w0 + l * DC + n4); p_a0 = *(const f32x4*)(F.rwkv_a0 + l * DC + n4); p_kk = *(const f32x4*)(F.rwkv_k_k + l * DC + n4); p_ka = *(const f32x4*)(F.rwkv_k_a + l * DC + n4); }
        const bf16* pc = P + PC_OFF + 1152 + 4 * lane; const f32x4 mu4 = *(const f32x4*)(mu + 1152 + 4 * lane);
        LAS bf16* c1dst = lane < 16 ? TW + 4 * lane : (lane < 32 ? XA + 4 * (lane - 16) : SG + 4 * (lane - 32));
        const int c1stride = lane < 32 ? 72 : 136;
#ifndef MK_CDUP
#define MK_CDUP 0
#endif
        for (int tb = 0; tb < 4; ++tb) {
            for (int c12 = 0; c12 <= ((MK_CDUP) & 1); ++c12) {
            if (c12) __syncthreads();
            {
                const int t0 = 32 * tb + 4 * wave;
                f32x4 prev = (f32x4){0.f, 0.f, 0.f, 0.f};
                if (t0 > 0 || n > 0) prev = unpack4(*(const u32x2*)(pc + (r0 + t0 - 1) * PINP));
#pragma unroll
                for (int i = 0; i < 4; ++i) {
                    const f32x4 cur = unpack4(*(const u32x2*)(pc + (r0 + t0 + i) * PINP));
                    const f32x4 xs = cur + (prev - cur) * mu4; prev = cur;
                    f32x4 y;
#pragma unroll
                    for (int e = 0; e < 4; ++e) y[e] = lane < 16 ? ftanh(xs[e]) : (lane < 32 ? xs[e] : fsigmoid(xs[e]));
                    *(LAS u32x2*)(c1dst + (4 * wave + i) * c1stride) = pack4(y); }
            }
            __syncthreads();
            for (int u = wave; u < 36; u += 8) {
                const int lora = u < 12 ? 0 : (u < 24 ? 1 : 2), nt = u - 12 * lora;
                f32x16 acc;
#pragma unroll
                for (int i = 0; i < 16; ++i) acc[i] = 0.f;
                const int nrow = 32 * nt + r;
                if (lora == 0) { const bf16* wr = F.RG2 + ((size_t)l * 384 + nrow) * 128 + 8 * hh; const LAS bf16* xr = SG + r * 136 + 8 * hh;
#pragma unroll
                    for (int ks = 0; ks < 8; ++ks) acc = __builtin_amdgcn_mfma_f32_32x32x16_bf16(*(const LAS bf16x8*)(xr + 16 * ks), *(const bf16x8*)(wr + 16 * ks), acc, 0, 0, 0);
                } else { const bf16* wr = (lora == 1 ? F.RW2 : F.RA2) + ((size_t)l * 384 + nrow) * 64 + 8 * hh; const LAS bf16* xr = (lora == 1 ? TW : XA) + r * 72 + 8 * hh;
#pragma unroll
                    for (int ks = 0; ks < 4; ++ks) acc = __builtin_amdgcn_mfma_f32_32x32x16_bf16(*(const LAS bf16x8*)(xr + 16 * ks), *(const bf16x8*)(wr + 16 * ks), acc, 0, 0, 0);
                }
                if (lora == 1) { LAS float* d = LW + 32 * nt + r;
#pragma unroll
                    for (int rg = 0; rg < 16; ++rg) d[((rg & 3) + 8 * (rg >> 2) + 4 * hh) * 384] = acc[rg];
                } else { LAS bf16* d = (lora == 0 ? LG : LAa) + 32 * nt + r;
#pragma unroll
                    for (int rg = 0; rg < 16; ++rg) d[((rg & 3) + 8 * (rg >> 2) + 4 * hh) * 384] = f2bf(acc[rg]); }
            }
            __syncthreads();
            }
            for (int c3r = 0; c3r <= (((MK_CDUP) >> 1) & 1); ++c3r)
            if (act3) {
                struct RowIn { u32x2 rc, kc, vc, rp, kp, vp; };
#define C3_LOAD(T, i) do { const int t_ = 32 * tb + rs + 4 * (i); const bf16* prow_ = P + (r0 + t_) * PINP + PC_OFF + n4; T.rc = *(const u32x2*)(prow_); T.kc = *(const u32x2*)(prow_ + 384); T.vc = *(const u32x2*)(prow_ + 768); \
        if (t_ > 0 || n > 0) { T.rp = *(const u32x2*)(prow_ - PINP); T.kp = *(const u32x2*)(prow_ - PINP + 384); T.vp = *(const u32x2*)(prow_ - PINP + 768); } else { T.rp = (u32x2){0u, 0u}; T.kp = T.rp; T.vp = T.rp; } } while (0)
                RowIn rin[2];
                C3_LOAD(rin[0], 0);
#pragma unroll
                for (int i = 0; i < 8; ++i) {
                    if (i + 1 < 8) C3_LOAD(rin[(i + 1) & 1], i + 1);
                    const RowIn& T = rin[i & 1];
                    const int tl = rs + 4 * i; const size_t row = r0 + 32 * tb + tl;
                    f32x4 rc = unpack4(T.rc), kc = unpack4(T.kc), vc = unpack4(T.vc);
                    const f32x4 rp = unpack4(T.rp), kp = unpack4(T.kp), vp = unpack4(T.vp);
                    rc = rc + (rp - rc) * p_mr; kc = kc + (kp - kc) * p_mk; vc = vc + (vp - vc) * p_mv;
                    const f32x4 lw = *(const LAS f32x4*)(LW + tl * 384 + n4), la = unpack4(*(const LAS u32x2*)(LAa + tl * 384 + n4));
                    const u32x2 lg = *(const LAS u32x2*)(LG + tl * 384 + n4);
                    const f32x4 kr = kc * p_kk;
                    const float ss = red16((kr[0] * kr[0] + kr[1] * kr[1]) + (kr[2] * kr[2] + kr[3] * kr[3]));
                    const float rn = __builtin_amdgcn_rsqf(fmaxf(ss, 1e-24f));
                    f32x4 dec, km, kk4, bv4;
#pragma unroll
                    for (int e = 0; e < 4; ++e) {
                        const float wv = -fsoftplus(-(p_w0[e] + lw[e])) - 0.5f; dec[e] = fexp(-fexp(wv));
                        const float a = fsigmoid(p_a0[e] + la[e]);
                        kk4[e] = kr[e] * rn; bv4[e] = kk4[e] * a;
                        km[e] = kc[e] * (1.f + (a - 1.f) * p_ka[e]); }
                    *(u32x2*)(F.R + row * DC + n4) = pack4(rc); *(u32x2*)(F.K + row * DC + n4) = pack4(km); *(u32x2*)(F.V + row * DC + n4) = pack4(vc);
                    *(f32x4*)(F.WD + row * DC + n4) = dec; *(u32x2*)(F.KK + row * DC + n4) = pack4(kk4); *(u32x2*)(F.BV + row * DC + n4) = pack4(bv4);
                    *(u32x2*)(Y + row * DM + 640 + n4) = lg;
                }
#undef C3_LOAD
            }
        }
    }
    __syncthreads();
}

__device__ __forceinline__ void rwkv_scan_item(Frame& F, const int it) {
#define SC_BAR() do { asm volatile("s_waitcnt lgkmcnt(0)" ::: "memory"); __builtin_amdgcn_s_barrier(); asm volatile("" ::: "memory"); } while (0)
    const int tid = opaque_tid();
    const int b = it / 24, h = (it % 24) >> 2, qt = it & 3;
    constexpr int CS = 16;
    constexpr int BUFF = 5 * CS * 64 + CS * 16;
    constexpr int OPF = CS * 16 * 16;
    constexpr int NCK = SEQ / CS;
    LAS float* buf = (LAS float*)F.lds;
    LAS float* opart = buf + 2 * BUFF;
    const size_t base = (size_t)b * SEQ * DC + 64 * h;
    if (tid >= 256) {
        const int lt = tid - 256, st = lt >> 4, q = lt & 15, vst = lt >> 2, vq = lt & 3;
        const size_t go = base + (size_t)st * DC + 4 * q;
        const bf16* gKK = F.KK + go; const bf16* gBV = F.BV + go; const bf16* gK = F.K + go; const bf16* gR = F.R + go; const float* gW = F.WD + go;
        const bf16* gV = F.V + base + (size_t)vst * DC + 16 * qt + 4 * vq;
        float* gO = F.O + base + 16 * qt + (size_t)(lt >> 4) * DC + (lt & 15);
        const bool ldv = lt < CS * 4;
        u32x2 kk0, bv0, k0, r0, v0 = (u32x2){0u, 0u}, kk1, bv1, k1, r1, v1 = (u32x2){0u, 0u}, kk2, bv2, k2, r2, v2 = (u32x2){0u, 0u}; f32x4 w0, w1, w2;
#define SC_LOAD(S, ck) do { const size_t _o = (size_t)(ck) * CS * DC; kk##S = *(const u32x2*)(gKK + _o); bv##S = *(const u32x2*)(gBV + _o); k##S = *(const u32x2*)(gK + _o); r##S = *(const u32x2*)(gR + _o); \
        w##S = *(const f32x4*)(gW + _o); if (ldv) v##S = *(const u32x2*)(gV + _o); } while (0)
#define SC_STORE(S, bb) do { LAS float* _b = (bb) + st * 64 + 4 * q; *(LAS f32x4*)(_b) = unpack4(kk##S); *(LAS f32x4*)(_b + CS * 64) = w##S; *(LAS f32x4*)(_b + 2 * CS * 64) = unpack4(bv##S); \
        *(LAS f32x4*)(_b + 3 * CS * 64) = unpack4(k##S); *(LAS f32x4*)(_b + 4 * CS * 64) = unpack4(r##S); if (ldv) *(LAS f32x4*)((bb) + 5 * CS * 64 + vst * 16 + 4 * vq) = unpack4(v##S); } while (0)
#define SC_FLUSH(ckf) do { const LAS f32x4* pp = (const LAS f32x4*)(opart + ((ckf) & 1) * OPF + lt * 16); const f32x4 a0 = pp[0], a1 = pp[1], a2 = pp[2], a3 = pp[3]; const f32x4 sm = (a0 + a1) + (a2 + a3); \
        gO[(size_t)(ckf) * CS * DC] = (sm[0] + sm[1]) + (sm[2] + sm[3]); } while (0)
#define SC_ITER(S, c) do { if ((c) > 0) SC_FLUSH((c) - 1); if ((c) + 1 < NCK) SC_STORE(S, buf + (((c) + 1) & 1) * BUFF); if ((c) + 4 < NCK) SC_LOAD(S, (c) + 4); SC_BAR(); } while (0)
        SC_LOAD(0, 0); SC_LOAD(1, 1); SC_LOAD(2, 2); SC_STORE(0, buf); SC_LOAD(0, 3);
        SC_BAR();
        for (int ck = 0; ck < NCK; ck += 3) {
            SC_ITER(1, ck);
            if (ck + 1 < NCK) SC_ITER(2, ck + 1);
            if (ck + 2 < NCK) SC_ITER(0, ck + 2);
        }
        SC_FLUSH(NCK - 1);
#undef SC_ITER
#undef SC_LOAD
#undef SC_STORE
#undef SC_FLUSH
    } else {
        const int gl = tid & 15, row = tid >> 4;
#define SC_READ(T, cbp, tt) do { T.kk = *(const LAS f32x4*)((cbp) + (tt) * 64 + 4 * gl); T.w = *(const LAS f32x4*)((cbp) + CS * 64 + (tt) * 64 + 4 * gl); T.bb = *(const LAS f32x4*)((cbp) + 2 * CS * 64 + (tt) * 64 + 4 * gl); \
        T.k = *(const LAS f32x4*)((cbp) + 3 * CS * 64 + (tt) * 64 + 4 * gl); T.r = *(const LAS f32x4*)((cbp) + 4 * CS * 64 + (tt) * 64 + 4 * gl); T.v = (cbp)[5 * CS * 64 + (tt) * 16 + row]; } while (0)
        struct StepIn { f32x4 kk, w, bb, k, r; float v; };
        SC_BAR();
        f32x2 sA = (f32x2){0.f, 0.f}, sB = (f32x2){0.f, 0.f};
        for (int ck = 0; ck < NCK; ++ck) {
            const LAS float* cb = buf + (ck & 1) * BUFF; LAS float* op = opart + (ck & 1) * OPF;
            StepIn sin[3];
            SC_READ(sin[0], cb, 0); SC_READ(sin[1], cb, 1);
#pragma unroll
            for (int tt = 0; tt < CS; ++tt) {
                if (tt + 2 < CS) SC_READ(sin[(tt + 2) % 3], cb, tt + 2);
                __builtin_amdgcn_sched_barrier(0);
                const StepIn& cur = sin[tt % 3];
                const f32x2 kkA = (f32x2){cur.kk[0], cur.kk[1]}, kkB = (f32x2){cur.kk[2], cur.kk[3]};
                f32x2 d2 = sA * kkA; d2 = sB * kkB + d2;
                const float p = red16(d2[0] + d2[1]);
                const f32x2 uA = (f32x2){cur.k[0], cur.k[1]} * cur.v, uB = (f32x2){cur.k[2], cur.k[3]} * cur.v;
                sA = sA * (f32x2){cur.w[0], cur.w[1]} + uA; sB = sB * (f32x2){cur.w[2], cur.w[3]} + uB;
                sA = sA - (f32x2){cur.bb[0], cur.bb[1]} * p; sB = sB - (f32x2){cur.bb[2], cur.bb[3]} * p;
                f32x2 o2 = sA * (f32x2){cur.r[0], cur.r[1]}; o2 = sB * (f32x2){cur.r[2], cur.r[3]} + o2;
                op[tt * 256 + tid] = o2[0] + o2[1];
                __builtin_amdgcn_sched_barrier(0);
            }
            SC_BAR();
        }
#undef SC_READ
    }
#undef SC_BAR
}
__device__ __forceinline__ void lru_fin_chunk(Frame& F, const int ch) {
    const int tid = opaque_tid(); if (tid >= 384) return;
    const int q = tid % 96, rs = tid / 96, b = ch >> 5, n = ch & 31;
    f32x4 hin = (f32x4){0.f, 0.f, 0.f, 0.f};
    for (int j = 0; j < n; ++j) { const f32x4 a = *(const f32x4*)(F.LRUSA + (size_t)(b * 32 + j) * DB + 4 * q), hh = *(const f32x4*)(F.LRUSH + (size_t)(b * 32 + j) * DB + 4 * q); hin = a * hin + hh; }
    bf16* Y = F.HY;
    for (int t0 = rs; t0 < 128; t0 += 32) {
        u32x2 a1[8], a2[8];
#pragma unroll
        for (int i = 0; i < 8; ++i) { const size_t row = (size_t)ch * 128 + t0 + 4 * i; a1[i] = *(const u32x2*)(Y + row * DM + 256 + 4 * q); a2[i] = *(const u32x2*)(F.Q2 + row * DB + 4 * q); }
#pragma unroll
        for (int i = 0; i < 8; ++i) { const size_t row = (size_t)ch * 128 + t0 + 4 * i; *(u32x2*)(Y + row * DM + 256 + 4 * q) = pack4(unpack4(a1[i]) + unpack4(a2[i]) * hin); }
    }
}
__device__ __forceinline__ void rwkv_fin_phase(Frame& F, const int l) {
    const int gw = F.vcu * NWAVES + F.wave, NGW = F.G * NWAVES, lane = opaque_tid() & 63, sub = lane >> 4, q = lane & 15;
    bf16* Y = F.HY;
    struct FinIn { f32x4 ov; u32x2 r, k, v, g; };
#define FIN_LOAD(T, idx_) do { const int m_ = (idx_) / 6, h_ = (idx_) - 6 * m_; const size_t o_ = (size_t)m_ * DC + 64 * h_ + 4 * q; T.ov = *(const f32x4*)(F.O + o_); T.r = *(const u32x2*)(F.R + o_); T.k = *(const u32x2*)(F.K + o_); \
        T.v = *(const u32x2*)(F.V + o_); T.g = *(const u32x2*)(Y + (size_t)m_ * DM + 640 + 64 * h_ + 4 * q); } while (0)
    FinIn fin[2];
    constexpr int NIT = (M * 6) / (256 * NWAVES * 4);
    const int idx0 = gw * 4 + sub, stride = NGW * 4;
    if (NGW * 4 * NIT != M * 6) return;
    FIN_LOAD(fin[0], idx0);
#pragma unroll 2
    for (int it = 0; it < NIT; ++it) {
        const int idx = idx0 + it * stride;
        if (it + 1 < NIT) { if (it & 1) FIN_LOAD(fin[0], idx + stride); else FIN_LOAD(fin[1], idx + stride); }
        const FinIn& T = (it & 1) ? fin[1] : fin[0];
        const int m = idx / 6, h = idx - 6 * m; const int n4 = 64 * h + 4 * q;
        const f32x4 ov = T.ov;
        const float mean = red16((ov[0] + ov[1]) + (ov[2] + ov[3])) * (1.f / 64.f);
        const f32x4 d = ov - mean;
        const float var = red16((d[0] * d[0] + d[1] * d[1]) + (d[2] * d[2] + d[3] * d[3])) * (1.f / 64.f);
        const float rstd = __builtin_amdgcn_rsqf(var + 64e-5f);
        const f32x4 lw = *(const f32x4*)(F.rwkv_ln_w + l * DC + n4), lb = *(const f32x4*)(F.rwkv_ln_b + l * DC + n4), rk = *(const f32x4*)(F.rwkv_r_k + l * DC + n4);
        const f32x4 r4 = unpack4(T.r), k4 = unpack4(T.k), v4 = unpack4(T.v);
        const f32x4 t4 = r4 * k4 * rk;
        const float bs = red16((t4[0] + t4[1]) + (t4[2] + t4[3]));
        const f32x4 g4 = unpack4(T.g);
        const f32x4 y = ((d * rstd) * lw + lb + v4 * bs) * g4;
        *(u32x2*)(Y + (size_t)m * DM + 640 + n4) = pack4(y);
    }
#undef FIN_LOAD
}
__device__ __forceinline__ void ffn_glu_phase(Frame& F, const int l) {
    constexpr int CG = DFF / 8, SEG = 32, NSEG = M / SEG;
    const int gt = F.vcu * (NWAVES * 64) + opaque_tid(), NGT = F.G * NWAVES * 64;
    for (int id = gt; id < NSEG * CG; id += NGT) {
        const int rsg = id / CG, cg8 = id - rsg * CG; const int col = 8 * cg8; const size_t row0 = (size_t)rsg * SEG;
        float w0[8], w1[8], w2[8], cb[8], x1[8], x2[8];
        { const float* cw = F.ffn_conv_w + (size_t)l * 3 * DFF + col; const float* cbp = F.ffn_conv_b + (size_t)l * DFF + col;
#pragma unroll
          for (int e = 0; e < 8; ++e) { w0[e] = cw[e]; w1[e] = cw[DFF + e]; w2[e] = cw[2 * DFF + e]; cb[e] = cbp[e]; x1[e] = 0.f; x2[e] = 0.f; } }
        if ((row0 & (SEQ - 1)) != 0) {
            const u32x4 a = *(const u32x4*)(F.UG + (row0 - 2) * DFF + col), bq = *(const u32x4*)(F.UG + (row0 - 1) * DFF + col);
            x2[0] = bflo(a.x); x2[1] = bfhi(a.x); x2[2] = bflo(a.y); x2[3] = bfhi(a.y); x2[4] = bflo(a.z); x2[5] = bfhi(a.z); x2[6] = bflo(a.w); x2[7] = bfhi(a.w);
            x1[0] = bflo(bq.x); x1[1] = bfhi(bq.x); x1[2] = bflo(bq.y); x1[3] = bfhi(bq.y); x1[4] = bflo(bq.z); x1[5] = bfhi(bq.z); x1[6] = bflo(bq.w); x1[7] = bfhi(bq.w);
        }
        u32x4 ga[4], va[4], gb[4], vb[4];
#define FF_LOAD(G_, V_, grp) do { _Pragma("unroll") for (int i_ = 0; i_ < 4; ++i_) { G_[i_] = *(const u32x4*)(F.UG + (row0 + 4 * (grp) + i_) * DFF + col); V_[i_] = *(const u32x4*)(F.UV + (row0 + 4 * (grp) + i_) * DFF + col); } } while (0)
#define FF_DO(G_, V_, grp) do { _Pragma("unroll") for (int i_ = 0; i_ < 4; ++i_) { const u32x4 gq = G_[i_], vq = V_[i_]; float x0[8], vv[8], y[8]; \
            x0[0] = bflo(gq.x); x0[1] = bfhi(gq.x); x0[2] = bflo(gq.y); x0[3] = bfhi(gq.y); x0[4] = bflo(gq.z); x0[5] = bfhi(gq.z); x0[6] = bflo(gq.w); x0[7] = bfhi(gq.w); \
            vv[0] = bflo(vq.x); vv[1] = bfhi(vq.x); vv[2] = bflo(vq.y); vv[3] = bfhi(vq.y); vv[4] = bflo(vq.z); vv[5] = bfhi(vq.z); vv[6] = bflo(vq.w); vv[7] = bfhi(vq.w); \
            _Pragma("unroll") for (int e = 0; e < 8; ++e) { const float gc = cb[e] + w0[e] * x2[e] + w1[e] * x1[e] + w2[e] * x0[e]; y[e] = fsilu(gc) * vv[e]; x2[e] = x1[e]; x1[e] = x0[e]; } \
            u32x4 o; o.x = pk2(y[0], y[1]); o.y = pk2(y[2], y[3]); o.z = pk2(y[4], y[5]); o.w = pk2(y[6], y[7]); \
            *(u32x4*)(F.UV + (row0 + 4 * (grp) + i_) * DFF + col) = o; } } while (0)
        FF_LOAD(ga, va, 0);
        for (int grp = 0; grp < SEG / 4; grp += 2) {
            FF_LOAD(gb, vb, grp + 1);
            FF_DO(ga, va, grp);
            if (grp + 2 < SEG / 4) FF_LOAD(ga, va, grp + 2);
            FF_DO(gb, vb, grp + 1);
        }
#undef FF_LOAD
#undef FF_DO
    }
}

__device__ __forceinline__ void ffn_fix_phase(Frame& F, const int l) {
    const int gt = F.vcu * (NWAVES * 64) + opaque_tid(), NGT = F.G * NWAVES * 64;
    constexpr int C4 = DFF / 4, NT = M / 256;
    const float* cw = F.ffn_conv_w + (size_t)l * 3 * DFF; const float* cbp = F.ffn_conv_b + (size_t)l * DFF;
    for (int id = gt; id < NT * C4; id += NGT) {
        const int pm = id / C4, c = 4 * (id - pm * C4);
        if ((pm & 15) == 0) continue;
        const f32x4 w0 = *(const f32x4*)(cw + c), w1 = *(const f32x4*)(cw + DFF + c), w2 = *(const f32x4*)(cw + 2 * DFF + c), cb = *(const f32x4*)(cbp + c);
        const f32x4 gm2 = *(const f32x4*)(F.TG + ((size_t)(pm - 1) * 2 + 0) * DFF + c), gm1 = *(const f32x4*)(F.TG + ((size_t)(pm - 1) * 2 + 1) * DFF + c);
        const f32x4 g0 = *(const f32x4*)(F.HG + ((size_t)pm * 2 + 0) * DFF + c), g1 = *(const f32x4*)(F.HG + ((size_t)pm * 2 + 1) * DFF + c);
        const f32x4 v0 = *(const f32x4*)(F.HV + ((size_t)pm * 2 + 0) * DFF + c), v1 = *(const f32x4*)(F.HV + ((size_t)pm * 2 + 1) * DFF + c);
        f32x4 h0, h1;
#pragma unroll
        for (int e = 0; e < 4; ++e) { const float a = cb[e] + w0[e] * gm2[e] + w1[e] * gm1[e] + w2[e] * g0[e], b = cb[e] + w0[e] * gm1[e] + w1[e] * g0[e] + w2[e] * g1[e];
            h0[e] = fsilu(a) * v0[e]; h1[e] = fsilu(b) * v1[e]; }
        *(u32x2*)(F.UV + ((size_t)pm * 256 + 0) * DFF + c) = pack4(h0); *(u32x2*)(F.UV + ((size_t)pm * 256 + 1) * DFF + c) = pack4(h1);
    }
}

struct Args { const float* in[35]; float* out; unsigned char* ws; int ph_lo, ph_hi; };
__device__ __forceinline__ void frame_init(Frame& F, LAS unsigned char* lds) {
    typedef const __attribute__((address_space(4))) Args* ArgP;
    ArgP ap = (ArgP)__builtin_amdgcn_kernarg_segment_ptr(); asm volatile("" : "+s"(ap));
    F.lds = lds; F.MISC = (volatile LAS unsigned*)(lds + MISC_OFF);
    F.wave = __builtin_amdgcn_readfirstlane(threadIdx.x >> 6);
    F.G = gridDim.x; { const int bx = blockIdx.x; F.vcu = (F.G % 8 == 0) ? (bx % 8) * (F.G / 8) + bx / 8 : bx; }
    unsigned char* ws = ap->ws;
    F.ctl = (gu32*)(ws + WS_CTL);
    F.x = ap->in[0]; F.c = ap->in[1]; F.w_mod = ap->in[2]; F.b_mod = ap->in[3]; F.norm_mix = ap->in[4]; F.w_in = ap->in[5]; F.w_out = ap->in[6];
    F.sgu_ln_g = ap->in[7]; F.sgu_ln_b = ap->in[8]; F.sgu_w = ap->in[9]; F.sgu_b = ap->in[10];
    F.lru_conv_w = ap->in[11]; F.lru_conv_b = ap->in[12]; F.lru_w_a = ap->in[13]; F.lru_b_a = ap->in[14]; F.lru_w_x = ap->in[15]; F.lru_b_x = ap->in[16]; F.lru_lambda = ap->in[17];
    F.rwkv_mu = ap->in[18]; F.rwkv_w0 = ap->in[19]; F.rwkv_w2 = ap->in[20]; F.rwkv_a0 = ap->in[21]; F.rwkv_a2 = ap->in[22]; F.rwkv_g2 = ap->in[23]; F.rwkv_k_k = ap->in[24]; F.rwkv_k_a = ap->in[25];
    F.rwkv_r_k = ap->in[26]; F.rwkv_ln_w = ap->in[27]; F.rwkv_ln_b = ap->in[28]; F.norm_ffn = ap->in[29]; F.ffn_w_up = ap->in[30]; F.ffn_conv_w = ap->in[31]; F.ffn_conv_b = ap->in[32];
    F.ffn_w_down = ap->in[33]; F.norm_final = ap->in[34]; F.out = ap->out;
    F.SGUW = (bf16*)(ws + WS_SMALL + SM_SGUW); F.LRUWA = (bf16*)(ws + WS_SMALL + SM_LRUWA); F.LRUWX = (bf16*)(ws + WS_SMALL + SM_LRUWX);
    F.RW2 = (bf16*)(ws + WS_SMALL + SM_RW2); F.RA2 = (bf16*)(ws + WS_SMALL + SM_RA2); F.RG2 = (bf16*)(ws + WS_SMALL + SM_RG2);
    F.MOD = (float*)(ws + WS_MOD); F.LRUSA = (float*)(ws + WS_LRUS); F.LRUSH = F.LRUSA + 256 * DB;
    F.WIN = (bf16*)(ws + WS_WIN); F.WOUT = (bf16*)(ws + WS_WOUT); F.WUP = (bf16*)(ws + WS_WUP); F.WDN = (bf16*)(ws + WS_WDN);
    F.HY = (bf16*)(ws + WS_HY); F.P = (bf16*)(ws + WS_P); F.UG = (bf16*)(ws + WS_P); F.UV = (bf16*)(ws + WS_UV); F.O = (float*)(ws + WS_P);
    F.R = (bf16*)(ws + WS_R); F.K = (bf16*)(ws + WS_K); F.V = (bf16*)(ws + WS_V); F.KK = (bf16*)(ws + WS_KK); F.BV = (bf16*)(ws + WS_BV); F.WD = (float*)(ws + WS_WD); F.Q2 = (bf16*)(ws + WS_Q2);
    F.SS = (float*)(ws + WS_SS); F.SW1 = (float*)(ws + WS_SW1); F.SW2 = (float*)(ws + WS_SW2);
    F.TG = (float*)(ws + WS_TG); F.HG = (float*)(ws + WS_HG); F.HV = (float*)(ws + WS_HV);
}
__global__ void __launch_bounds__(NWAVES * 64, 2) mk_fwd(Args args) {
    extern __shared__ __attribute__((aligned(16))) unsigned char lds_raw[];
    LAS unsigned char* const lds = (LAS unsigned char*)lds_raw;
    for (int u = threadIdx.x; u < (LDS_BYTES - LDSCTL_OFF) / 4; u += NWAVES * 64) ((LAS unsigned*)(lds + LDSCTL_OFF))[u] = 0u;
    __syncthreads();
#if MK_MODE == 2
    XcdBarrier bar = xcd_barrier_post((unsigned*)((gu32*)(args.ws + WS_CTL) + CW_BAR), (volatile LAS unsigned*)(lds + MISC_OFF) + 8);
#define GRID_BAR() xcd_barrier(bar)
#elif MK_MODE == 1
    cg::grid_group grid = cg::this_grid();
#define GRID_BAR() grid.sync()
#else
#define GRID_BAR() do { } while (0)
#endif
    const int lo = args.ph_lo, hi = args.ph_hi;
#define IN(k) (lo <= (k) && (k) < hi)
#ifndef MK_PHMASK
#define MK_PHMASK 0xFFF
#endif
#define EN(t) (((MK_PHMASK) >> (t)) & 1)
#ifndef MK_DUPMASK
#define MK_DUPMASK 0
#endif
#define REP2(t) (((MK_DUPMASK) >> (t)) & 1)
#define SEAM(k) do { if (IN(k) && IN((k) + 1)) GRID_BAR(); } while (0)
#define PH_BEGIN(t, k) if (EN(t) && IN(k)) { for (int rep = 0; rep <= REP2(t); ++rep) { if (rep) GRID_BAR(); Frame F; frame_init(F, lds); \
        const float* mod_l = F.MOD + (size_t)l * NB * NMOD; const float* Xin = (l == 0) ? F.x : F.out; (void)mod_l; (void)Xin;
#define PH_END(k) } } SEAM(k);

    { const int l = 0; PH_BEGIN(0, 0) p0_prologue(F); PH_END(0) }
    for (int l = 0; l < NL; ++l) {
        const int pb = 1 + 10 * l;
        if (l == 0) { PH_BEGIN(1, pb + 0) sw_phase(F); norm0_phase(F, F.x, F.norm_mix, mod_l, 1, F.HY); PH_END(pb + 0) }
        PH_BEGIN(2, pb + 1) pg8::Gemm g{F.HY, F.WIN + (size_t)l * PINP * DM, M, PINP, DM}; pg8::StaticOrder S; S.init(M, PINP, F.G, (int)blockIdx.x);
            pg8::EpiBf16N E{F.P, PINP, F.SS, F.SW1 + (size_t)l * NB * PINP, PINP, SEQ};
            pg8::gemm_phase<pg8::EpiBf16N, pg8::StaticOrder, true, true>(F.lds, g, S, E); PH_END(pb + 1)
        PH_BEGIN(3, pb + 2) for (int ch = F.vcu; ch < M / 128; ch += F.G) mix_chunk(F, l, ch); PH_END(pb + 2)
        PH_BEGIN(4, pb + 3)
            if (F.G >= 256) { if (F.vcu < 192) rwkv_scan_item(F, F.vcu); else if (rep == 0) for (int ch = F.vcu - 192; ch < M / 128; ch += F.G - 192) lru_fin_chunk(F, ch); }
            else { for (int it = F.vcu; it < 192; it += F.G) { rwkv_scan_item(F, it); __syncthreads(); } if (rep == 0) for (int ch = F.vcu; ch < M / 128; ch += F.G) lru_fin_chunk(F, ch); }
        PH_END(pb + 3)
        PH_BEGIN(5, pb + 4) rwkv_fin_phase(F, l); PH_END(pb + 4)
        PH_BEGIN(6, pb + 5) pg8::Gemm g{F.HY, F.WOUT + (size_t)l * DM * DM, M, DM, DM}; pg8::StaticOrder S; S.init(M, DM, F.G, (int)blockIdx.x);
            pg8::EpiResNorm E{Xin, F.out, DM, mod_l + 2 * DM, NMOD, SEQ, F.P, F.norm_ffn + l * DM, mod_l + 4 * DM, F.SS};
            pg8::gemm_phase<pg8::EpiResNorm, pg8::StaticOrder, true, true>(F.lds, g, S, E); PH_END(pb + 5)
        PH_BEGIN(8, pb + 7) pg8::Gemm g{F.P, F.WUP + (size_t)l * DUP * DM, M, DUP, DM}; pg8::StaticOrder S; S.init(M, DUP, F.G, (int)blockIdx.x);
            pg8::EpiGLU E{F.UV, DFF, F.ffn_conv_w + (size_t)l * 3 * DFF, F.ffn_conv_b + (size_t)l * DFF, F.TG, F.HG, F.HV, (LAS float*)(F.lds + TAIL_OFF), F.SS, F.SW2 + (size_t)l * NB * DUP, DUP, SEQ};
            pg8::gemm_phase<pg8::EpiGLU, pg8::StaticOrder, true, true>(F.lds, g, S, E); PH_END(pb + 7)
        PH_BEGIN(9, pb + 8) ffn_fix_phase(F, l); PH_END(pb + 8)
        PH_BEGIN(10, pb + 9) pg8::Gemm g{F.UV, F.WDN + (size_t)l * DM * DFF, M, DM, DFF}; pg8::StaticOrder S; S.init(M, DM, F.G, (int)blockIdx.x);
            if (l + 1 < NL) { pg8::EpiResNorm E{F.out, F.out, DM, mod_l + 5 * DM, NMOD, SEQ, F.HY, F.norm_mix + (l + 1) * DM, mod_l + (size_t)NB * NMOD + 1 * DM, F.SS};
                pg8::gemm_phase<pg8::EpiResNorm, pg8::StaticOrder, true, true>(F.lds, g, S, E); }
            else { pg8::EpiRes E{F.out, F.out, DM, mod_l + 5 * DM, NMOD, SEQ};
                pg8::gemm_phase<pg8::EpiRes, pg8::StaticOrder, true, true>(F.lds, g, S, E); } PH_END(pb + 9)
    }
    { const int l = 0; PH_BEGIN(11, NPHASE - 1) final_norm_phase(F, F.out, F.norm_final); PH_END(NPHASE - 1) }
#undef IN
#undef SEAM
}

extern "C" void kernel_launch(void* const* d_in, const int* in_sizes, int n_in, void* d_out, int out_size, void* d_ws, size_t ws_size, hipStream_t stream) {
    static int grid = 0;
    if (grid == 0) {
        if (n_in != 35 || in_sizes[0] != M * DM || out_size != M * DM || ws_size < WS_END) { fprintf(stderr, "kernel_launch: unexpected shapes (n_in %d, in0 %d, out %d, ws %zu); nothing launched\n", n_in, n_in > 0 ? in_sizes[0] : -1, out_size, ws_size); grid = -1; return; }
        int dev = 0, cus = 0, per_cu = 0;
        if (hipGetDevice(&dev) != hipSuccess || hipDeviceGetAttribute(&cus, hipDeviceAttributeMultiprocessorCount, dev) != hipSuccess) { grid = -1; return; }
        if (hipFuncSetAttribute((const void*)mk_fwd, hipFuncAttributeMaxDynamicSharedMemorySize, LDS_BYTES) != hipSuccess) { fprintf(stderr, "kernel_launch: hipFuncSetAttribute failed\n"); grid = -1; return; }
        if (hipOccupancyMaxActiveBlocksPerMultiprocessor(&per_cu, (const void*)mk_fwd, NWAVES * 64, LDS_BYTES) != hipSuccess || per_cu < 1) { fprintf(stderr, "kernel_launch: occupancy query says %d blocks per CU\n", per_cu); per_cu = 1; }
        (void)hipGetLastError();
        grid = cus;
    }
    if (grid < 0) return;
    Args a{};
    for (int i = 0; i < 35; ++i) a.in[i] = (const float*)d_in[i];
    a.out = (float*)d_out; a.ws = (unsigned char*)d_ws;
#if MK_MODE == 0
    for (int ph = 0; ph < NPHASE; ++ph) { a.ph_lo = ph; a.ph_hi = ph + 1; hipLaunchKernelGGL(mk_fwd, dim3(grid), dim3(NWAVES * 64), LDS_BYTES, stream, a); }
#else
    (void)hipMemsetAsync((char*)d_ws + WS_CTL, 0, CTL_ZERO_BYTES, stream);
    a.ph_lo = 0; a.ph_hi = NPHASE;
#if MK_MODE == 1
    void* kargs[] = {&a};
    hipError_t e = hipLaunchCooperativeKernel((const void*)mk_fwd, dim3(grid), dim3(NWAVES * 64), kargs, LDS_BYTES, stream);
    if (e != hipSuccess) fprintf(stderr, "kernel_launch: cooperative launch failed: %s (grid %d)\n", hipGetErrorString(e), grid);
#else
    hipLaunchKernelGGL(mk_fwd, dim3(grid), dim3(NWAVES * 64), LDS_BYTES, stream, a);
#endif
#endif
}
```

Baseline: 3.137 ms.

## Overlap SGU/LRU chunks with RWKV scan and narrow scan intermediates to bf16

Splits mix_chunk into templated parts. Only the RWKV preprocessing runs before the scan, while the SGU and RG-LRU chunk work now runs on the workgroups left idle during the RWKV scan phase, and the LRU finish moves into the following phase. The log-decay and scan output buffers become bf16 instead of f32, with the exp moved into the scan's LDS staging. The scan's V layout and output writes are vectorised and reduced with DPP. Several __syncthreads become lighter LDS-only barriers. This cuts global traffic and fills idle CUs, at the cost of bf16 precision on decay and scan output, and if G<256 the extra work becomes serial.

```diff
diff --git a/kernel.hip b/kernel.hip
--- a/kernel.hip
+++ b/kernel.hip
@@ -400,7 +400,8 @@
 constexpr size_t WS_P = 128 * MiB;
 constexpr size_t WS_UV = 304 * MiB;
 constexpr size_t WS_R = 304 * MiB, WS_K = 328 * MiB, WS_V = 352 * MiB, WS_KK = 376 * MiB, WS_BV = 400 * MiB;
-constexpr size_t WS_WD = 424 * MiB;
+constexpr size_t WS_LD = 424 * MiB;
+constexpr size_t WS_O = 448 * MiB;
 constexpr size_t WS_Q2 = 472 * MiB;
 constexpr size_t WS_TG = 496 * MiB, WS_HG = 500 * MiB, WS_HV = 504 * MiB;
 constexpr size_t WS_END = 512 * MiB;
@@ -528,8 +529,7 @@
     bf16 *SGUW, *LRUWA, *LRUWX, *RW2, *RA2, *RG2;
     float *MOD, *LRUSA, *LRUSH;
     bf16 *WIN, *WOUT, *WUP, *WDN;
-    bf16 *HY, *P, *UG, *UV, *R, *K, *V, *KK, *BV, *Q2;
-    float *O, *WD;
+    bf16 *HY, *P, *UG, *UV, *R, *K, *V, *KK, *BV, *Q2, *O, *LD;
     float *TG, *HG, *HV;
     float *SS, *SW1, *SW2;
 };
@@ -700,6 +700,8 @@
     __syncthreads();
 }
 
+#define LDS_BAR() do { asm volatile("s_waitcnt lgkmcnt(0)" ::: "memory"); __builtin_amdgcn_s_barrier(); asm volatile("" ::: "memory"); } while (0)
+template <int PARTS  >
 __device__ __forceinline__ void mix_chunk(Frame& F, const int l, const int ch) {
     const int wave = F.wave;
     const int n = ch & 31; const size_t r0 = (size_t)ch * 128;
@@ -708,8 +710,8 @@
 #ifndef MK_MIXDUP
 #define MK_MIXDUP 0
 #endif
-    for (int mrep = 0; mrep <= ((MK_MIXDUP) & 1); ++mrep) {
-        if (mrep) __syncthreads();
+    if (PARTS & 1) for (int mrep = 0; mrep <= ((MK_MIXDUP) & 1); ++mrep) {
+        if (mrep) LDS_BAR();
         const int tid = opaque_tid(), lane = tid & 63, r = lane & 31, hh = lane >> 5;
         LAS bf16* VT = (LAS bf16*)lds;
         LAS f32x2* ST = (LAS f32x2*)(lds + 69632);
@@ -722,14 +724,14 @@
             v[8 * i + 0] = e0; v[8 * i + 1] = e1; v[8 * i + 2] = e2; v[8 * i + 3] = e3; v[8 * i + 4] = e4; v[8 * i + 5] = e5; v[8 * i + 6] = e6; v[8 * i + 7] = e7;
             s += ((e0 + e1) + (e2 + e3)) + ((e4 + e5) + (e6 + e7)); ss += ((e0 * e0 + e1 * e1) + (e2 * e2 + e3 * e3)) + ((e4 * e4 + e5 * e5) + (e6 * e6 + e7 * e7)); }
         ST[q * 128 + t] = (f32x2){s, ss};
-        __syncthreads();
+        LDS_BAR();
         const f32x2 a0 = ST[t], a1 = ST[128 + t], a2 = ST[256 + t], a3 = ST[384 + t];
         const float mean = ((a0.x + a1.x) + (a2.x + a3.x)) * (1.f / 256.f), ex2 = ((a0.y + a1.y) + (a2.y + a3.y)) * (1.f / 256.f);
         const float rstd = __builtin_amdgcn_rsqf(fmaxf(ex2 - mean * mean, 0.f) + 1e-5f);
         const float* lg = F.sgu_ln_g + l * DA + 64 * q; const float* lb = F.sgu_ln_b + l * DA + 64 * q;
 #pragma unroll
         for (int i = 0; i < 64; ++i) VT[(64 * q + i) * 136 + t] = f2bf((v[i] - mean) * rstd * lg[i] + lb[i]);
-        __syncthreads();
+        LDS_BAR();
         const int h = wave >> 1, dh = wave & 1;
         const bf16* Wg = F.SGUW + (size_t)(l * 4 + h) * 128 * 128;
         const LAS bf16* vrow = VT + (64 * h + 32 * dh + r) * 136 + 8 * hh;
@@ -757,9 +759,9 @@
                 *(u32x2*)(Y + row * DM + c4) = pack4(y); }
         }
     }
-    __syncthreads();
-    for (int mrep = 0; mrep <= (((MK_MIXDUP) >> 1) & 1); ++mrep) {
-        if (mrep) __syncthreads();
+    LDS_BAR();
+    if (PARTS & 2) for (int mrep = 0; mrep <= (((MK_MIXDUP) >> 1) & 1); ++mrep) {
+        if (mrep) LDS_BAR();
         const int tid = opaque_tid(), lane = tid & 63, r = lane & 31, hh = lane >> 5;
         LAS bf16* XC = (LAS bf16*)lds;
         LAS float* LA = (LAS float*)(lds + 25088);
@@ -785,7 +787,7 @@
                     const f32x4 xc = cb + cw0 * x3 + cw1 * x2 + cw2 * x1 + cw3 * x0; x3 = x2; x2 = x1; x1 = x0;
                     *(LAS u32x2*)(XC + (8 * rs + i) * 392 + c4) = pack4(xc); }
             }
-            __syncthreads();
+            LDS_BAR();
             for (int k = 0; k < 3; ++k) {
                 const int id = wave + 8 * k, mat = id / 12, hb = (id % 12) >> 1, jt = id & 1;
                 const bf16* Wt = (mat ? F.LRUWX : F.LRUWA) + (size_t)((l * 6 + hb) * 64 + 32 * jt + r) * 64 + 8 * hh;
@@ -800,7 +802,7 @@
 #pragma unroll
                 for (int rg = 0; rg < 16; ++rg) dst[((rg & 3) + 8 * (rg >> 2) + 4 * hh) * DB] = acc[rg];
             }
-            __syncthreads();
+            LDS_BAR();
             if (act) {
 #pragma unroll 2
                 for (int i = 0; i < 8; ++i) { const int tl = rs + 4 * i;
@@ -812,12 +814,12 @@
                         bv[e] = __builtin_amdgcn_sqrtf(fmaxf(fnegexpm1(2.f * la), 0.f)) * (fsigmoid(ip[e]) * xc[e]); }
                     *(LAS f32x4*)(LA + tl * DB + c4) = av; *(LAS f32x4*)(BT + tl * DB + c4) = bv; }
             }
-            __syncthreads();
+            LDS_BAR();
             if (act) {
 #pragma unroll 8
                 for (int i = 0; i < 32; ++i) { const float a = LA[i * DB + tid], bt = BT[i * DB + tid]; hst = a * hst + bt; ca *= a; LA[i * DB + tid] = hst; BT[i * DB + tid] = ca; }
             }
-            __syncthreads();
+            LDS_BAR();
             if (act) {
                 u32x2 yg[8];
 #pragma unroll
@@ -831,9 +833,9 @@
         }
         if (act) { F.LRUSA[(size_t)ch * DB + tid] = ca; F.LRUSH[(size_t)ch * DB + tid] = hst; }
     }
-    __syncthreads();
-    for (int mrep = 0; mrep <= (((MK_MIXDUP) >> 2) & 1); ++mrep) {
-        if (mrep) __syncthreads();
+    LDS_BAR();
+    if (PARTS & 4) for (int mrep = 0; mrep <= (((MK_MIXDUP) >> 2) & 1); ++mrep) {
+        if (mrep) LDS_BAR();
         const int tid = opaque_tid(), lane = tid & 63, r = lane & 31, hh = lane >> 5;
         LAS bf16* TW = (LAS bf16*)lds;
         LAS bf16* XA = TW + 32 * 72;
@@ -854,7 +856,7 @@
 #endif
         for (int tb = 0; tb < 4; ++tb) {
             for (int c12 = 0; c12 <= ((MK_CDUP) & 1); ++c12) {
-            if (c12) __syncthreads();
+            if (c12) LDS_BAR();
             {
                 const int t0 = 32 * tb + 4 * wave;
                 f32x4 prev = (f32x4){0.f, 0.f, 0.f, 0.f};
@@ -868,7 +870,7 @@
                     for (int e = 0; e < 4; ++e) y[e] = lane < 16 ? ftanh(xs[e]) : (lane < 32 ? xs[e] : fsigmoid(xs[e]));
                     *(LAS u32x2*)(c1dst + (4 * wave + i) * c1stride) = pack4(y); }
             }
-            __syncthreads();
+            LDS_BAR();
             for (int u = wave; u < 36; u += 8) {
                 const int lora = u < 12 ? 0 : (u < 24 ? 1 : 2), nt = u - 12 * lora;
                 f32x16 acc;
@@ -889,7 +891,7 @@
 #pragma unroll
                     for (int rg = 0; rg < 16; ++rg) d[((rg & 3) + 8 * (rg >> 2) + 4 * hh) * 384] = f2bf(acc[rg]); }
             }
-            __syncthreads();
+            LDS_BAR();
             }
             for (int c3r = 0; c3r <= (((MK_CDUP) >> 1) & 1); ++c3r)
             if (act3) {
@@ -914,19 +916,19 @@
                     f32x4 dec, km, kk4, bv4;
 #pragma unroll
                     for (int e = 0; e < 4; ++e) {
-                        const float wv = -fsoftplus(-(p_w0[e] + lw[e])) - 0.5f; dec[e] = fexp(-fexp(wv));
+                        const float wv = -fsoftplus(-(p_w0[e] + lw[e])) - 0.5f; dec[e] = -fexp(wv);
                         const float a = fsigmoid(p_a0[e] + la[e]);
                         kk4[e] = kr[e] * rn; bv4[e] = kk4[e] * a;
                         km[e] = kc[e] * (1.f + (a - 1.f) * p_ka[e]); }
                     *(u32x2*)(F.R + row * DC + n4) = pack4(rc); *(u32x2*)(F.K + row * DC + n4) = pack4(km); *(u32x2*)(F.V + row * DC + n4) = pack4(vc);
-                    *(f32x4*)(F.WD + row * DC + n4) = dec; *(u32x2*)(F.KK + row * DC + n4) = pack4(kk4); *(u32x2*)(F.BV + row * DC + n4) = pack4(bv4);
+                    *(u32x2*)(F.LD + row * DC + n4) = pack4(dec); *(u32x2*)(F.KK + row * DC + n4) = pack4(kk4); *(u32x2*)(F.BV + row * DC + n4) = pack4(bv4);
                     *(u32x2*)(Y + row * DM + 640 + n4) = lg;
                 }
 #undef C3_LOAD
             }
         }
     }
-    __syncthreads();
+    LDS_BAR();
 }
 
 __device__ __forceinline__ void rwkv_scan_item(Frame& F, const int it) {
@@ -943,17 +945,20 @@
     if (tid >= 256) {
         const int lt = tid - 256, st = lt >> 4, q = lt & 15, vst = lt >> 2, vq = lt & 3;
         const size_t go = base + (size_t)st * DC + 4 * q;
-        const bf16* gKK = F.KK + go; const bf16* gBV = F.BV + go; const bf16* gK = F.K + go; const bf16* gR = F.R + go; const float* gW = F.WD + go;
+        const bf16* gKK = F.KK + go; const bf16* gBV = F.BV + go; const bf16* gK = F.K + go; const bf16* gR = F.R + go; const bf16* gW = F.LD + go;
         const bf16* gV = F.V + base + (size_t)vst * DC + 16 * qt + 4 * vq;
-        float* gO = F.O + base + 16 * qt + (size_t)(lt >> 4) * DC + (lt & 15);
+        const int fg = lt >> 6, frow = (lt >> 2) & 15, fqd = lt & 3;
+        bf16* gO = F.O + base + 16 * qt + (size_t)(4 * fg + fqd) * DC + frow;
         const bool ldv = lt < CS * 4;
-        u32x2 kk0, bv0, k0, r0, v0 = (u32x2){0u, 0u}, kk1, bv1, k1, r1, v1 = (u32x2){0u, 0u}, kk2, bv2, k2, r2, v2 = (u32x2){0u, 0u}; f32x4 w0, w1, w2;
+        u32x2 kk0, bv0, k0, r0, v0 = (u32x2){0u, 0u}, kk1, bv1, k1, r1, v1 = (u32x2){0u, 0u}, kk2, bv2, k2, r2, v2 = (u32x2){0u, 0u}, w0, w1, w2;
 #define SC_LOAD(S, ck) do { const size_t _o = (size_t)(ck) * CS * DC; kk##S = *(const u32x2*)(gKK + _o); bv##S = *(const u32x2*)(gBV + _o); k##S = *(const u32x2*)(gK + _o); r##S = *(const u32x2*)(gR + _o); \
-        w##S = *(const f32x4*)(gW + _o); if (ldv) v##S = *(const u32x2*)(gV + _o); } while (0)
-#define SC_STORE(S, bb) do { LAS float* _b = (bb) + st * 64 + 4 * q; *(LAS f32x4*)(_b) = unpack4(kk##S); *(LAS f32x4*)(_b + CS * 64) = w##S; *(LAS f32x4*)(_b + 2 * CS * 64) = unpack4(bv##S); \
-        *(LAS f32x4*)(_b + 3 * CS * 64) = unpack4(k##S); *(LAS f32x4*)(_b + 4 * CS * 64) = unpack4(r##S); if (ldv) *(LAS f32x4*)((bb) + 5 * CS * 64 + vst * 16 + 4 * vq) = unpack4(v##S); } while (0)
-#define SC_FLUSH(ckf) do { const LAS f32x4* pp = (const LAS f32x4*)(opart + ((ckf) & 1) * OPF + lt * 16); const f32x4 a0 = pp[0], a1 = pp[1], a2 = pp[2], a3 = pp[3]; const f32x4 sm = (a0 + a1) + (a2 + a3); \
-        gO[(size_t)(ckf) * CS * DC] = (sm[0] + sm[1]) + (sm[2] + sm[3]); } while (0)
+        w##S = *(const u32x2*)(gW + _o); if (ldv) v##S = *(const u32x2*)(gV + _o); } while (0)
+#define SC_STORE(S, bb) do { LAS float* _b = (bb) + st * 64 + 4 * q; *(LAS f32x4*)(_b) = unpack4(kk##S); { const f32x4 ld_ = unpack4(w##S); *(LAS f32x4*)(_b + CS * 64) = (f32x4){fexp(ld_[0]), fexp(ld_[1]), fexp(ld_[2]), fexp(ld_[3])}; } *(LAS f32x4*)(_b + 2 * CS * 64) = unpack4(bv##S); \
+        *(LAS f32x4*)(_b + 3 * CS * 64) = unpack4(k##S); *(LAS f32x4*)(_b + 4 * CS * 64) = unpack4(r##S); if (ldv) { const f32x4 vv_ = unpack4(v##S); LAS float* _v = (bb) + 5 * CS * 64 + (4 * vq) * CS + vst; _v[0] = vv_[0]; _v[CS] = vv_[1]; _v[2 * CS] = vv_[2]; _v[3 * CS] = vv_[3]; } } while (0)
+#define SC_FLUSH(ckf) do { const LAS f32x4* pp = (const LAS f32x4*)(opart + ((ckf) & 1) * OPF + fg * 1024 + 64 * frow + 16 * fqd); \
+        f32x4 sm = (pp[0] + pp[1]) + (pp[2] + pp[3]); \
+        _Pragma("unroll") for (int e_ = 0; e_ < 4; ++e_) { float x_ = sm[e_]; x_ += dppf<0xB1>(x_); x_ += dppf<0x4E>(x_); sm[e_] = x_; } \
+        gO[(size_t)(ckf) * CS * DC] = f2bf(fqd == 0 ? sm[0] : (fqd == 1 ? sm[1] : (fqd == 2 ? sm[2] : sm[3]))); } while (0)
 #define SC_ITER(S, c) do { if ((c) > 0) SC_FLUSH((c) - 1); if ((c) + 1 < NCK) SC_STORE(S, buf + (((c) + 1) & 1) * BUFF); if ((c) + 4 < NCK) SC_LOAD(S, (c) + 4); SC_BAR(); } while (0)
         SC_LOAD(0, 0); SC_LOAD(1, 1); SC_LOAD(2, 2); SC_STORE(0, buf); SC_LOAD(0, 3);
         SC_BAR();
@@ -970,13 +975,16 @@
     } else {
         const int gl = tid & 15, row = tid >> 4;
 #define SC_READ(T, cbp, tt) do { T.kk = *(const LAS f32x4*)((cbp) + (tt) * 64 + 4 * gl); T.w = *(const LAS f32x4*)((cbp) + CS * 64 + (tt) * 64 + 4 * gl); T.bb = *(const LAS f32x4*)((cbp) + 2 * CS * 64 + (tt) * 64 + 4 * gl); \
-        T.k = *(const LAS f32x4*)((cbp) + 3 * CS * 64 + (tt) * 64 + 4 * gl); T.r = *(const LAS f32x4*)((cbp) + 4 * CS * 64 + (tt) * 64 + 4 * gl); T.v = (cbp)[5 * CS * 64 + (tt) * 16 + row]; } while (0)
-        struct StepIn { f32x4 kk, w, bb, k, r; float v; };
+        T.k = *(const LAS f32x4*)((cbp) + 3 * CS * 64 + (tt) * 64 + 4 * gl); T.r = *(const LAS f32x4*)((cbp) + 4 * CS * 64 + (tt) * 64 + 4 * gl); } while (0)
+        struct StepIn { f32x4 kk, w, bb, k, r; };
         SC_BAR();
         f32x2 sA = (f32x2){0.f, 0.f}, sB = (f32x2){0.f, 0.f};
         for (int ck = 0; ck < NCK; ++ck) {
             const LAS float* cb = buf + (ck & 1) * BUFF; LAS float* op = opart + (ck & 1) * OPF;
             StepIn sin[3];
+            f32x4 vr[4], oq;
+#pragma unroll
+            for (int j = 0; j < 4; ++j) vr[j] = *(const LAS f32x4*)(cb + 5 * CS * 64 + row * CS + 4 * j);
             SC_READ(sin[0], cb, 0); SC_READ(sin[1], cb, 1);
 #pragma unroll
             for (int tt = 0; tt < CS; ++tt) {
@@ -986,12 +994,13 @@
                 const f32x2 kkA = (f32x2){cur.kk[0], cur.kk[1]}, kkB = (f32x2){cur.kk[2], cur.kk[3]};
                 f32x2 d2 = sA * kkA; d2 = sB * kkB + d2;
                 const float p = red16(d2[0] + d2[1]);
-                const f32x2 uA = (f32x2){cur.k[0], cur.k[1]} * cur.v, uB = (f32x2){cur.k[2], cur.k[3]} * cur.v;
+                const float vv = vr[tt >> 2][tt & 3];
+                const f32x2 uA = (f32x2){cur.k[0], cur.k[1]} * vv, uB = (f32x2){cur.k[2], cur.k[3]} * vv;
                 sA = sA * (f32x2){cur.w[0], cur.w[1]} + uA; sB = sB * (f32x2){cur.w[2], cur.w[3]} + uB;
                 sA = sA - (f32x2){cur.bb[0], cur.bb[1]} * p; sB = sB - (f32x2){cur.bb[2], cur.bb[3]} * p;
                 f32x2 o2 = sA * (f32x2){cur.r[0], cur.r[1]}; o2 = sB * (f32x2){cur.r[2], cur.r[3]} + o2;
-                op[tt * 256 + tid] = o2[0] + o2[1];
-                __builtin_amdgcn_sched_barrier(0);
+                oq[tt & 3] = o2[0] + o2[1];
+                if ((tt & 3) == 3) *(LAS f32x4*)(op + (tt >> 2) * 1024 + 4 * tid) = oq;
             }
             SC_BAR();
         }
@@ -1016,8 +1025,8 @@
 __device__ __forceinline__ void rwkv_fin_phase(Frame& F, const int l) {
     const int gw = F.vcu * NWAVES + F.wave, NGW = F.G * NWAVES, lane = opaque_tid() & 63, sub = lane >> 4, q = lane & 15;
     bf16* Y = F.HY;
-    struct FinIn { f32x4 ov; u32x2 r, k, v, g; };
-#define FIN_LOAD(T, idx_) do { const int m_ = (idx_) / 6, h_ = (idx_) - 6 * m_; const size_t o_ = (size_t)m_ * DC + 64 * h_ + 4 * q; T.ov = *(const f32x4*)(F.O + o_); T.r = *(const u32x2*)(F.R + o_); T.k = *(const u32x2*)(F.K + o_); \
+    struct FinIn { u32x2 ov, r, k, v, g; };
+#define FIN_LOAD(T, idx_) do { const int m_ = (idx_) / 6, h_ = (idx_) - 6 * m_; const size_t o_ = (size_t)m_ * DC + 64 * h_ + 4 * q; T.ov = *(const u32x2*)(F.O + o_); T.r = *(const u32x2*)(F.R + o_); T.k = *(const u32x2*)(F.K + o_); \
         T.v = *(const u32x2*)(F.V + o_); T.g = *(const u32x2*)(Y + (size_t)m_ * DM + 640 + 64 * h_ + 4 * q); } while (0)
     FinIn fin[2];
     constexpr int NIT = (M * 6) / (256 * NWAVES * 4);
@@ -1030,7 +1039,7 @@
         if (it + 1 < NIT) { if (it & 1) FIN_LOAD(fin[0], idx + stride); else FIN_LOAD(fin[1], idx + stride); }
         const FinIn& T = (it & 1) ? fin[1] : fin[0];
         const int m = idx / 6, h = idx - 6 * m; const int n4 = 64 * h + 4 * q;
-        const f32x4 ov = T.ov;
+        const f32x4 ov = unpack4(T.ov);
         const float mean = red16((ov[0] + ov[1]) + (ov[2] + ov[3])) * (1.f / 64.f);
         const f32x4 d = ov - mean;
         const float var = red16((d[0] * d[0] + d[1] * d[1]) + (d[2] * d[2] + d[3] * d[3])) * (1.f / 64.f);
@@ -1117,8 +1126,8 @@
     F.RW2 = (bf16*)(ws + WS_SMALL + SM_RW2); F.RA2 = (bf16*)(ws + WS_SMALL + SM_RA2); F.RG2 = (bf16*)(ws + WS_SMALL + SM_RG2);
     F.MOD = (float*)(ws + WS_MOD); F.LRUSA = (float*)(ws + WS_LRUS); F.LRUSH = F.LRUSA + 256 * DB;
     F.WIN = (bf16*)(ws + WS_WIN); F.WOUT = (bf16*)(ws + WS_WOUT); F.WUP = (bf16*)(ws + WS_WUP); F.WDN = (bf16*)(ws + WS_WDN);
-    F.HY = (bf16*)(ws + WS_HY); F.P = (bf16*)(ws + WS_P); F.UG = (bf16*)(ws + WS_P); F.UV = (bf16*)(ws + WS_UV); F.O = (float*)(ws + WS_P);
-    F.R = (bf16*)(ws + WS_R); F.K = (bf16*)(ws + WS_K); F.V = (bf16*)(ws + WS_V); F.KK = (bf16*)(ws + WS_KK); F.BV = (bf16*)(ws + WS_BV); F.WD = (float*)(ws + WS_WD); F.Q2 = (bf16*)(ws + WS_Q2);
+    F.HY = (bf16*)(ws + WS_HY); F.P = (bf16*)(ws + WS_P); F.UG = (bf16*)(ws + WS_P); F.UV = (bf16*)(ws + WS_UV); F.O = (bf16*)(ws + WS_O);
+    F.R = (bf16*)(ws + WS_R); F.K = (bf16*)(ws + WS_K); F.V = (bf16*)(ws + WS_V); F.KK = (bf16*)(ws + WS_KK); F.BV = (bf16*)(ws + WS_BV); F.LD = (bf16*)(ws + WS_LD); F.Q2 = (bf16*)(ws + WS_Q2);
     F.SS = (float*)(ws + WS_SS); F.SW1 = (float*)(ws + WS_SW1); F.SW2 = (float*)(ws + WS_SW2);
     F.TG = (float*)(ws + WS_TG); F.HG = (float*)(ws + WS_HG); F.HV = (float*)(ws + WS_HV);
 }
@@ -1158,12 +1167,12 @@
         PH_BEGIN(2, pb + 1) pg8::Gemm g{F.HY, F.WIN + (size_t)l * PINP * DM, M, PINP, DM}; pg8::StaticOrder S; S.init(M, PINP, F.G, (int)blockIdx.x);
             pg8::EpiBf16N E{F.P, PINP, F.SS, F.SW1 + (size_t)l * NB * PINP, PINP, SEQ};
             pg8::gemm_phase<pg8::EpiBf16N, pg8::StaticOrder, true, true>(F.lds, g, S, E); PH_END(pb + 1)
-        PH_BEGIN(3, pb + 2) for (int ch = F.vcu; ch < M / 128; ch += F.G) mix_chunk(F, l, ch); PH_END(pb + 2)
+        PH_BEGIN(3, pb + 2) for (int ch = F.vcu; ch < M / 128; ch += F.G) mix_chunk<4>(F, l, ch); PH_END(pb + 2)
         PH_BEGIN(4, pb + 3)
-            if (F.G >= 256) { if (F.vcu < 192) rwkv_scan_item(F, F.vcu); else if (rep == 0) for (int ch = F.vcu - 192; ch < M / 128; ch += F.G - 192) lru_fin_chunk(F, ch); }
-            else { for (int it = F.vcu; it < 192; it += F.G) { rwkv_scan_item(F, it); __syncthreads(); } if (rep == 0) for (int ch = F.vcu; ch < M / 128; ch += F.G) lru_fin_chunk(F, ch); }
+            if (F.G >= 256) { if (F.vcu < 192) rwkv_scan_item(F, F.vcu); else if (rep == 0) for (int ch = F.vcu - 192; ch < M / 128; ch += F.G - 192) mix_chunk<3>(F, l, ch); }
+            else { for (int it = F.vcu; it < 192; it += F.G) { rwkv_scan_item(F, it); __syncthreads(); } if (rep == 0) for (int ch = F.vcu; ch < M / 128; ch += F.G) mix_chunk<3>(F, l, ch); }
         PH_END(pb + 3)
-        PH_BEGIN(5, pb + 4) rwkv_fin_phase(F, l); PH_END(pb + 4)
+        PH_BEGIN(5, pb + 4) for (int ch = F.vcu; ch < M / 128; ch += F.G) lru_fin_chunk(F, ch); rwkv_fin_phase(F, l); PH_END(pb + 4)
         PH_BEGIN(6, pb + 5) pg8::Gemm g{F.HY, F.WOUT + (size_t)l * DM * DM, M, DM, DM}; pg8::StaticOrder S; S.init(M, DM, F.G, (int)blockIdx.x);
             pg8::EpiResNorm E{Xin, F.out, DM, mod_l + 2 * DM, NMOD, SEQ, F.P, F.norm_ffn + l * DM, mod_l + 4 * DM, F.SS};
             pg8::gemm_phase<pg8::EpiResNorm, pg8::StaticOrder, true, true>(F.lds, g, S, E); PH_END(pb + 5)
```

After: 3.062 ms. 1.02x faster.
